# Kernel tuning notes

Measured on AMD Instinct MI355X. Metric: run time of the kernel, lower is better.

## Reference

```python
import jax, jax.numpy as jnp
from jax import lax
import numpy as np

D_MODEL = 2048
BATCH = 4
SEQ = 2048
DEPTH = 4

CHUNK = 64
Q_BLOCK = 128
MIX_W = D_MODEL // 2
N_BRANCH = 3
MLA_HEADS = 8
MLA_NOPE = 128
MLA_ROPE = 64
MLA_QK = MLA_NOPE + MLA_ROPE
MLA_V = MIX_W // MLA_HEADS
Q_LORA = D_MODEL // 4
KV_LORA = D_MODEL // 8
ROPE_THETA = 10000.0
FOX_DH = 128
FOX_HEADS = MIX_W // FOX_DH
CH_DH = 128
CH_HEADS = MIX_W // CH_DH
LEFT_CHUNKS = 8
BAND = (LEFT_CHUNKS + 1) * CHUNK
REL_CLIP = 128
N_REL = 2 * REL_CLIP + 1
MEM_LEN = 256
X_HEADS = 4
X_DH = 128
D_FF = 4 * D_MODEL
EPS = 1e-6
NEG = -1e30

SPLIT_SIZES = (Q_LORA, KV_LORA, MLA_ROPE, 3 * FOX_HEADS * FOX_DH, FOX_HEADS,
               3 * CH_HEADS * CH_DH, N_BRANCH * D_MODEL)
D_IN = sum(SPLIT_SIZES)
SPLIT_CUTS = tuple(int(c) for c in np.cumsum(SPLIT_SIZES)[:-1])


def rms_norm(x, g):
    xf = x.astype(jnp.float32)
    y = xf * lax.rsqrt(jnp.mean(xf * xf, axis=-1, keepdims=True) + EPS)
    return (y * g.astype(jnp.float32)).astype(x.dtype)


def rope_tables(seq):
    pos = jnp.arange(seq, dtype=jnp.float32)
    inv = ROPE_THETA ** (-jnp.arange(0, MLA_ROPE, 2, dtype=jnp.float32) / MLA_ROPE)
    ang = pos[:, None] * inv[None, :]
    return jnp.cos(ang), jnp.sin(ang)


def apply_rope(x, cos, sin):
    x1, x2 = jnp.split(x, 2, axis=-1)
    c = cos.astype(x.dtype)[None, :, None, :]
    s = sin.astype(x.dtype)[None, :, None, :]
    return jnp.concatenate([x1 * c - x2 * s, x1 * s + x2 * c], axis=-1)


def block_sweep_attention(q, k, v, cum=None):
    B, S, H, Dk = q.shape
    scale = Dk ** -0.5
    nq = S // Q_BLOCK
    qb = jnp.moveaxis(q.reshape(B, nq, Q_BLOCK, H, Dk), 1, 0)
    k_pos = jnp.arange(S)
    if cum is None:
        xs = (jnp.arange(nq), qb)
    else:
        cb = jnp.moveaxis(cum.reshape(B, nq, Q_BLOCK, H), 1, 0)
        cum_k = jnp.transpose(cum, (0, 2, 1))[:, :, None, :]
        xs = (jnp.arange(nq), qb, cb)

    def body(xs_):
        i, q_i = xs_[0], xs_[1]
        q_pos = i * Q_BLOCK + jnp.arange(Q_BLOCK)
        s = jnp.einsum('bqhd,bkhd->bhqk', q_i, k).astype(jnp.float32) * scale
        if cum is None:
            allowed = (k_pos // CHUNK)[None, :] <= (q_pos // CHUNK)[:, None]
        else:
            allowed = k_pos[None, :] <= q_pos[:, None]
            s = s + jnp.transpose(xs_[2], (0, 2, 1))[..., None] - cum_k
        s = jnp.where(allowed[None, None], s, NEG)
        p = jax.nn.softmax(s, axis=-1).astype(v.dtype)
        return jnp.einsum('bhqk,bkhd->bqhd', p, v)

    out = lax.map(body, xs)
    return jnp.moveaxis(out, 0, 1).reshape(B, S, H, v.shape[-1])


def mla_branch(c_q_raw, c_kv_raw, k_r_raw, g_cq, w_uq, g_ckv, w_ukv, g_qn, g_kn, cos, sin):
    B, S, _ = c_q_raw.shape
    q = (rms_norm(c_q_raw, g_cq) @ w_uq).reshape(B, S, MLA_HEADS, MLA_QK)
    kv = (rms_norm(c_kv_raw, g_ckv) @ w_ukv).reshape(B, S, MLA_HEADS, MLA_NOPE + MLA_V)
    k_nope, v = kv[..., :MLA_NOPE], kv[..., MLA_NOPE:]
    k_rope = jnp.broadcast_to(k_r_raw[:, :, None, :], (B, S, MLA_HEADS, MLA_ROPE))
    k = jnp.concatenate([k_nope, k_rope], axis=-1)
    q = rms_norm(q, g_qn)
    k = rms_norm(k, g_kn)
    q = jnp.concatenate([q[..., :MLA_NOPE], apply_rope(q[..., MLA_NOPE:], cos, sin)], axis=-1)
    k = jnp.concatenate([k[..., :MLA_NOPE], apply_rope(k[..., MLA_NOPE:], cos, sin)], axis=-1)
    o = block_sweep_attention(q, k, v)
    return o.reshape(B, S, MIX_W)


def fox_branch(qkv, f_logit, b_f, g_qn, g_kn):
    B, S, _ = qkv.shape
    qkv = qkv.reshape(B, S, 3, FOX_HEADS, FOX_DH)
    q = rms_norm(qkv[:, :, 0], g_qn)
    k = rms_norm(qkv[:, :, 1], g_kn)
    v = qkv[:, :, 2]
    log_f = jax.nn.log_sigmoid(f_logit.astype(jnp.float32) + b_f.astype(jnp.float32))
    cum = jnp.cumsum(log_f, axis=1)
    o = block_sweep_attention(q, k, v, cum)
    return o.reshape(B, S, MIX_W)


def chunk_band_branch(qkv, rel_bias, g_qn, g_kn):
    B, S, _ = qkv.shape
    n_chunks = S // CHUNK
    pad = LEFT_CHUNKS * CHUNK
    qkv = qkv.reshape(B, S, 3, CH_HEADS, CH_DH)
    q = rms_norm(qkv[:, :, 0], g_qn)
    k = rms_norm(qkv[:, :, 1], g_kn)
    v = qkv[:, :, 2]
    band_idx = (jnp.arange(n_chunks) * CHUNK)[:, None] + jnp.arange(BAND)[None, :]
    kp = jnp.pad(k, ((0, 0), (pad, 0), (0, 0), (0, 0)))
    vp = jnp.pad(v, ((0, 0), (pad, 0), (0, 0), (0, 0)))
    kb = kp[:, band_idx]
    vb = vp[:, band_idx]
    qc = q.reshape(B, n_chunks, CHUNK, CH_HEADS, CH_DH)
    s = jnp.einsum('bcqhd,bckhd->bchqk', qc, kb).astype(jnp.float32) * (CH_DH ** -0.5)
    rel = (jnp.arange(CHUNK)[:, None] + pad) - jnp.arange(BAND)[None, :]
    bias = rel_bias.astype(jnp.float32)[:, jnp.clip(rel, -REL_CLIP, REL_CLIP) + REL_CLIP]
    valid = band_idx >= pad
    s = jnp.where(valid[None, :, None, None, :], s + bias[None, None], NEG)
    p = jax.nn.softmax(s, axis=-1).astype(v.dtype)
    o = jnp.einsum('bchqk,bckhd->bcqhd', p, vb)
    return o.reshape(B, S, MIX_W)


def memory_cross_attention(h, mem_n, w_xq, w_xkv, g_qn, g_kn, w_xo):
    B, S, _ = h.shape
    M = mem_n.shape[1]
    q = rms_norm((h @ w_xq).reshape(B, S, X_HEADS, X_DH), g_qn)
    kv = (mem_n @ w_xkv).reshape(B, M, 2, X_HEADS, X_DH)
    k = rms_norm(kv[:, :, 0], g_kn)
    v = kv[:, :, 1]
    s = jnp.einsum('bshd,bmhd->bhsm', q, k).astype(jnp.float32) * (X_DH ** -0.5)
    p = jax.nn.softmax(s, axis=-1).astype(v.dtype)
    o = jnp.einsum('bhsm,bmhd->bshd', p, v).reshape(B, S, X_HEADS * X_DH)
    return o @ w_xo


def setup_inputs(seed: int = 0) -> dict:
    key = jax.random.key(seed)
    ks = jax.random.split(key, 32)
    f32 = jnp.float32

    def nrm(k, shape, scale):
        return jax.random.normal(k, shape, f32) * scale

    def gain(k, shape):
        return 1.0 + 0.02 * jax.random.normal(k, shape, f32)

    L = DEPTH
    return {
        'x': nrm(ks[0], (BATCH, SEQ, D_MODEL), 1.0),
        'mem': nrm(ks[1], (BATCH, MEM_LEN, D_MODEL), 1.0),
        'g_mix': gain(ks[2], (L, D_MODEL)),
        'w_in': nrm(ks[3], (L, D_MODEL, D_IN), D_MODEL ** -0.5),
        'g_cq': gain(ks[4], (L, Q_LORA)),
        'w_uq': nrm(ks[5], (L, Q_LORA, MLA_HEADS * MLA_QK), Q_LORA ** -0.5),
        'g_ckv': gain(ks[6], (L, KV_LORA)),
        'w_ukv': nrm(ks[7], (L, KV_LORA, MLA_HEADS * (MLA_NOPE + MLA_V)), KV_LORA ** -0.5),
        'g_mla_q': gain(ks[8], (L, MLA_QK)),
        'g_mla_k': gain(ks[9], (L, MLA_QK)),
        'b_f': 3.0 + 0.1 * jax.random.normal(ks[10], (L, FOX_HEADS), f32),
        'g_fox_q': gain(ks[11], (L, FOX_DH)),
        'g_fox_k': gain(ks[12], (L, FOX_DH)),
        'rel_bias': nrm(ks[13], (L, CH_HEADS, N_REL), 0.5),
        'g_ch_q': gain(ks[14], (L, CH_DH)),
        'g_ch_k': gain(ks[15], (L, CH_DH)),
        'w_br': nrm(ks[16], (L, N_BRANCH, MIX_W, D_MODEL), MIX_W ** -0.5),
        'w_out': nrm(ks[17], (L, D_MODEL, D_MODEL), D_MODEL ** -0.5),
        'g_cross': gain(ks[18], (L, D_MODEL)),
        'g_mem': gain(ks[19], (L, D_MODEL)),
        'w_xq': nrm(ks[20], (L, D_MODEL, X_HEADS * X_DH), D_MODEL ** -0.5),
        'w_xkv': nrm(ks[21], (L, D_MODEL, 2 * X_HEADS * X_DH), D_MODEL ** -0.5),
        'g_x_q': gain(ks[22], (L, X_DH)),
        'g_x_k': gain(ks[23], (L, X_DH)),
        'w_xo': nrm(ks[24], (L, X_HEADS * X_DH, D_MODEL), (X_HEADS * X_DH) ** -0.5),
        'g_mlp': gain(ks[25], (L, D_MODEL)),
        'w_1': nrm(ks[26], (L, D_MODEL, D_FF), D_MODEL ** -0.5),
        'w_2': nrm(ks[27], (L, D_FF, D_MODEL), D_FF ** -0.5),
    }


def reference(x, mem, g_mix, w_in, g_cq, w_uq, g_ckv, w_ukv, g_mla_q, g_mla_k, b_f,
              g_fox_q, g_fox_k, rel_bias, g_ch_q, g_ch_k, w_br, w_out, g_cross, g_mem,
              w_xq, w_xkv, g_x_q, g_x_k, w_xo, g_mlp, w_1, w_2):
    B, S, _ = x.shape
    cos, sin = rope_tables(S)
    for l in range(DEPTH):
        h = rms_norm(x, g_mix[l])
        z = h @ w_in[l]
        c_q, c_kv, k_r, fox_qkv, fox_f, ch_qkv, gate_logits = jnp.split(z, SPLIT_CUTS, axis=-1)
        y_a = mla_branch(c_q, c_kv, k_r, g_cq[l], w_uq[l], g_ckv[l], w_ukv[l],
                         g_mla_q[l], g_mla_k[l], cos, sin)
        y_b = fox_branch(fox_qkv, fox_f, b_f[l], g_fox_q[l], g_fox_k[l])
        y_c = chunk_band_branch(ch_qkv, rel_bias[l], g_ch_q[l], g_ch_k[l])
        ys = jnp.stack([y_a, y_b, y_c], axis=2)
        proj = jnp.einsum('bsnc,ncd->bsnd', ys, w_br[l])
        gates = jax.nn.sigmoid(gate_logits.astype(jnp.float32)).astype(x.dtype)
        gates = gates.reshape(B, S, N_BRANCH, D_MODEL)
        merged = jnp.einsum('bsnd,bsnd->bsd', gates, proj)
        x = x + merged @ w_out[l]
        x = x + memory_cross_attention(rms_norm(x, g_cross[l]), rms_norm(mem, g_mem[l]),
                                       w_xq[l], w_xkv[l], g_x_q[l], g_x_k[l], w_xo[l])
        hm = rms_norm(x, g_mlp[l])
        x = x + jnp.square(jax.nn.relu(hm @ w_1[l])) @ w_2[l]
    return x
```

## Files before the change

### kernel.hip

```cpp
#include <hip/hip_runtime.h>
#include <cstdio>
#include <cstdint>

#ifndef MK_PER_PHASE
#define MK_PER_PHASE 0
#endif

#ifndef ATTN_SIMPLE
#define ATTN_SIMPLE 0
#endif

namespace pg8 {
#define PG8_LAS __attribute__((address_space(3)))
typedef unsigned short bf16_t;
typedef short bf16x8 __attribute__((ext_vector_type(8)));
typedef float f32x4 __attribute__((ext_vector_type(4)));
typedef unsigned u32x4 __attribute__((ext_vector_type(4)));
constexpr int BM = 256, BK = 64, HALF = 128, HTB = HALF * BK * 2  , STAGE_BYTES = 8 * HTB, NXCD = 8, WGM = 8;

__host__ __device__ __forceinline__ int lds_byte(int r, int c) { const int st = (r >> 4) * 2 + (c >> 5), rr = r & 15, cc = c & 31, ob = rr * 64 + cc * 2; return st * 1024 + (ob ^ (((ob >> 9) & 1) << 5)); }
__host__ __device__ __forceinline__ void stage_rc(int b, int& R, int& C) { const int st = b / 1024, sb = b % 1024, swz = sb ^ (((sb >> 9) & 1) << 5); R = (st >> 1) * 16 + swz / 64; C = (st & 1) * 32 + (swz % 64) / 2; }
__host__ __device__ __forceinline__ int perm32(int rho) { const int n = rho >> 4, i = rho & 15; return 8 * (i >> 2) + 4 * n + (i & 3); }

struct Unit { int pm, pn, z; };
struct Gemm { const bf16_t* A; const bf16_t* Bt; int M, N, K; size_t zA, zB; };

struct StaticOrder {
    int nM, nN, nwg, G, c;
    __host__ __device__ void init(int M, int N, int G_, int c_) { nM = M / BM; nN = N / BM; nwg = nM * nN; G = G_; c = c_; }
    __host__ __device__ bool next(int i, Unit& u) const {
        const long L = (long)i * G + c; if (L >= nwg) return false;
        int wgid = (int)L; { const int q = nwg / NXCD, r = nwg % NXCD, xcd = wgid % NXCD, off = wgid / NXCD; wgid = (xcd < r ? xcd * (q + 1) : r * (q + 1) + (xcd - r) * q) + off; }
        const int nig = WGM * nN, gid = wgid / nig, fm = gid * WGM, gsz = (nM - fm) < WGM ? (nM - fm) : WGM;
        u.pm = fm + ((wgid % nig) % gsz); u.pn = (wgid % nig) / gsz; u.z = 0; return true;
    }
    __device__ __forceinline__ void a_ready(const Unit&) const {}
    __device__ __forceinline__ void done(const Unit&) const {}
};

template <int NZ> struct ZOrder {
    StaticOrder so;
    __host__ __device__ void init(int M, int N, int G_, int c_) { so.init(M, N, G_, c_); }
    __host__ __device__ bool next(int i, Unit& u) const { if (!so.next(i / NZ, u)) return false; u.z = i % NZ; return true; }
    __device__ __forceinline__ void a_ready(const Unit&) const {}
    __device__ __forceinline__ void done(const Unit&) const {}
};

__device__ __forceinline__ unsigned cvt_pk_bf16(float lo, float hi) { unsigned r; asm volatile("v_cvt_pk_bf16_f32 %0, %1, %2" : "=v"(r) : "v"(lo), "v"(hi)); return r; }
typedef float f32x2 __attribute__((ext_vector_type(2)));
template <class Epi, class Sched, bool ALIGN_EPI = false, bool SP2 = false>
__device__ __forceinline__ void gemm_phase(PG8_LAS unsigned char* lds, const Gemm g, const Sched& S, const Epi& E) {
    int tid_ = threadIdx.x; asm volatile("" : "+v"(tid_));
    const int tid = tid_, wid = __builtin_amdgcn_readfirstlane(tid >> 6), lane = tid & 63, wr = wid >> 2, wc = wid & 3, fr = lane & 15, fq = lane >> 4;
    const int K = g.K, nt = K / BK;
    unsigned voffA[2], voffB[2];
#pragma unroll
    for (int i = 0; i < 2; ++i) { int R, C; stage_rc(tid * 16 + i * 8192, R, C); const int Rb = Epi::PERM ? ((R & ~31) + perm32(R & 31)) : R;
        voffA[i] = (unsigned)(R * K + C) * 2u; voffB[i] = (unsigned)(Rb * K + C) * 2u; }
    const size_t kstep = (size_t)(BK * 2);
    const size_t hstep = (size_t)HALF * K * 2;
    const size_t tstep = 2 * hstep;
    const unsigned ldsw = (unsigned)wid * 1024u;
    const int aoff = lds_byte(wr * 64 + fr, fq * 8), boff = lds_byte(wc * 32 + fr, fq * 8);
#define PG8_SA(b, h) (((b) * 2 + (h)) * HTB)
#define PG8_SB(b, h) ((4 + (b) * 2 + (h)) * HTB)
#define PG8_STAGE(bufoff, gbase, voff) do { _Pragma("unroll") for (int _i = 0; _i < 2; ++_i) \
        __builtin_amdgcn_global_load_lds((const unsigned*)((const char*)(gbase) + (voff)[_i]), (PG8_LAS unsigned*)(lds + (bufoff) + ldsw + _i * 8192), 16, 0, 0); } while (0)
#define PG8_LDA(dst, b, h) do { _Pragma("unroll") for (int m = 0; m < 4; ++m) _Pragma("unroll") for (int k = 0; k < 2; ++k) dst[m][k] = *(const PG8_LAS bf16x8*)(lds + PG8_SA(b, h) + aoff + m * 2048 + k * 1024); } while (0)
#define PG8_LDB(dst, b, h) do { _Pragma("unroll") for (int n = 0; n < 2; ++n) _Pragma("unroll") for (int k = 0; k < 2; ++k) dst[n][k] = *(const PG8_LAS bf16x8*)(lds + PG8_SB(b, h) + boff + n * 2048 + k * 1024); } while (0)
#define PG8_MMA(ai, bj, At, Bt) do { __builtin_amdgcn_s_setprio(1); _Pragma("unroll") for (int m = 0; m < 4; ++m) _Pragma("unroll") for (int n = 0; n < 2; ++n) _Pragma("unroll") for (int k = 0; k < 2; ++k) \
        acc[ai][bj][m][n] = __builtin_amdgcn_mfma_f32_16x16x32_bf16(Bt[n][k], At[m][k], acc[ai][bj][m][n], 0, 0, 0); __builtin_amdgcn_s_setprio(0); } while (0)
#define PG8_WAIT_V(n) asm volatile("s_waitcnt vmcnt(" #n ")" ::: "memory")
#define PG8_WAIT_L(n) asm volatile("s_waitcnt lgkmcnt(" #n ")" ::: "memory")
#define PG8_BAR __builtin_amdgcn_s_barrier()
#define PG8_SCHED __builtin_amdgcn_sched_barrier(0)
    Unit cur, nxt; int ui = 0;
    if (!S.next(0, cur)) return;
    f32x4 acc[2][2][4][2];
#pragma unroll
    for (int a = 0; a < 2; ++a)
#pragma unroll
        for (int b = 0; b < 2; ++b)
#pragma unroll
            for (int m = 0; m < 4; ++m)
#pragma unroll
                for (int n = 0; n < 2; ++n) acc[a][b][m][n] = (f32x4){0.f, 0.f, 0.f, 0.f};
    bf16x8 At[4][2], B0[2][2], B1[2][2];
    const char* cA = (const char*)g.A + (size_t)cur.pm * tstep + (size_t)cur.z * g.zA; const char* cB = (const char*)g.Bt + (size_t)cur.pn * tstep + (size_t)cur.z * g.zB;
    S.a_ready(cur);
    if constexpr (SP2) {
        PG8_STAGE(PG8_SB(0, 0), cB, voffB); PG8_STAGE(PG8_SB(0, 1), cB + hstep, voffB); PG8_STAGE(PG8_SA(0, 0), cA, voffA); PG8_STAGE(PG8_SA(0, 1), cA + hstep, voffA);
        if (wr == 1) PG8_BAR;
        PG8_WAIT_V(2); PG8_BAR;
        PG8_STAGE(PG8_SB(1, 0), cB + kstep, voffB); PG8_STAGE(PG8_SA(1, 0), cA + kstep, voffA); PG8_STAGE(PG8_SB(1, 1), cB + hstep + kstep, voffB);
        PG8_WAIT_V(6); PG8_BAR;
    } else {
        PG8_STAGE(PG8_SB(0, 0), cB, voffB); PG8_STAGE(PG8_SA(0, 0), cA, voffA); PG8_STAGE(PG8_SB(0, 1), cB + hstep, voffB); PG8_STAGE(PG8_SA(0, 1), cA + hstep, voffA);
        if (wr == 1) PG8_BAR;
        PG8_WAIT_V(4); PG8_BAR;
        PG8_STAGE(PG8_SB(1, 0), cB + kstep, voffB); PG8_STAGE(PG8_SA(1, 0), cA + kstep, voffA); PG8_STAGE(PG8_SB(1, 1), cB + hstep + kstep, voffB);
        PG8_WAIT_V(6); PG8_BAR;
    }
    for (;;) {
        const bool has_next = S.next(ui + 1, nxt);
        const char* nA = has_next ? (const char*)g.A + (size_t)nxt.pm * tstep + (size_t)nxt.z * g.zA : cA; const char* nB = has_next ? (const char*)g.Bt + (size_t)nxt.pn * tstep + (size_t)nxt.z * g.zB : cB;
#pragma unroll 1
        for (int t = 0; t < nt; t += 2) {
            const bool last = (t == nt - 2);
            const char* a1 = cA + (size_t)(t + 1) * kstep;
            const char* a2 = last ? nA : cA + (size_t)(t + 2) * kstep; const char* b2 = last ? nB : cB + (size_t)(t + 2) * kstep;
            const char* a3 = a2 + kstep; const char* b3 = b2 + kstep;
            if (last && has_next) S.a_ready(nxt);
            if constexpr (SP2) {
            PG8_LDB(B0, 0, 0); PG8_LDB(B1, 0, 1); PG8_SCHED; PG8_LDA(At, 0, 0); PG8_STAGE(PG8_SA(1, 1), a1 + hstep, voffA);
            PG8_WAIT_V(8); PG8_WAIT_L(0); PG8_BAR; PG8_MMA(0, 0, At, B0); PG8_MMA(0, 1, At, B1); PG8_BAR; PG8_SCHED;
            PG8_LDA(At, 0, 1); PG8_STAGE(PG8_SB(0, 0), b2, voffB); PG8_STAGE(PG8_SB(0, 1), b2 + hstep, voffB); PG8_STAGE(PG8_SA(0, 0), a2, voffA);
            PG8_WAIT_V(8); PG8_WAIT_L(0); PG8_BAR; PG8_MMA(1, 0, At, B0); PG8_MMA(1, 1, At, B1); PG8_BAR; PG8_SCHED;
            PG8_LDB(B0, 1, 0); PG8_LDB(B1, 1, 1); PG8_SCHED; PG8_LDA(At, 1, 0); PG8_STAGE(PG8_SA(0, 1), a2 + hstep, voffA);
            PG8_WAIT_V(8); PG8_WAIT_L(0); PG8_BAR; PG8_MMA(0, 0, At, B0); PG8_MMA(0, 1, At, B1); PG8_BAR; PG8_SCHED;
            PG8_LDA(At, 1, 1); PG8_STAGE(PG8_SB(1, 0), b3, voffB); PG8_STAGE(PG8_SB(1, 1), b3 + hstep, voffB); PG8_STAGE(PG8_SA(1, 0), a3, voffA);
            PG8_WAIT_V(8); PG8_WAIT_L(0); PG8_BAR; PG8_MMA(1, 0, At, B0); PG8_MMA(1, 1, At, B1); PG8_BAR; PG8_SCHED;
            } else {
            PG8_LDB(B0, 0, 0); PG8_SCHED; PG8_LDA(At, 0, 0); PG8_STAGE(PG8_SA(1, 1), a1 + hstep, voffA);
            PG8_WAIT_L(8); PG8_BAR; PG8_WAIT_L(0); PG8_MMA(0, 0, At, B0); PG8_BAR; PG8_SCHED;
            PG8_LDB(B1, 0, 1); PG8_STAGE(PG8_SB(0, 0), b2, voffB);
            PG8_BAR; PG8_WAIT_L(0); PG8_MMA(0, 1, At, B1); PG8_BAR;
            PG8_LDA(At, 0, 1); PG8_STAGE(PG8_SA(0, 0), a2, voffA);
            PG8_BAR; PG8_WAIT_L(0); PG8_MMA(1, 0, At, B0); PG8_BAR; PG8_SCHED;
            PG8_STAGE(PG8_SB(0, 1), b2 + hstep, voffB);
            PG8_WAIT_V(6); PG8_BAR; PG8_MMA(1, 1, At, B1); PG8_BAR;
            PG8_LDB(B0, 1, 0); PG8_SCHED; PG8_LDA(At, 1, 0); PG8_STAGE(PG8_SA(0, 1), a2 + hstep, voffA);
            PG8_WAIT_L(8); PG8_BAR; PG8_WAIT_L(0); PG8_MMA(0, 0, At, B0); PG8_BAR; PG8_SCHED;
            PG8_LDB(B1, 1, 1); PG8_STAGE(PG8_SB(1, 0), b3, voffB);
            PG8_BAR; PG8_WAIT_L(0); PG8_MMA(0, 1, At, B1); PG8_BAR;
            PG8_LDA(At, 1, 1); PG8_STAGE(PG8_SA(1, 0), a3, voffA);
            PG8_BAR; PG8_WAIT_L(0); PG8_MMA(1, 0, At, B0); PG8_BAR; PG8_SCHED;
            PG8_STAGE(PG8_SB(1, 1), b3 + hstep, voffB);
            PG8_WAIT_V(6); PG8_BAR; PG8_MMA(1, 1, At, B1); PG8_BAR;
            }
        }
        if constexpr (ALIGN_EPI) { if (wr == 0) PG8_BAR; }
        if constexpr (!Epi::AFTER_DRAIN) { E(acc, cur, wr, wc, fr, fq); S.done(cur); }
        if (!has_next) break;
#pragma unroll
        for (int a = 0; a < 2; ++a)
#pragma unroll
            for (int b = 0; b < 2; ++b)
#pragma unroll
                for (int m = 0; m < 4; ++m)
#pragma unroll
                    for (int n = 0; n < 2; ++n) acc[a][b][m][n] = (f32x4){0.f, 0.f, 0.f, 0.f};
        cur = nxt; cA = nA; cB = nB; ++ui;
        if constexpr (ALIGN_EPI) { if (wr == 1) PG8_BAR; }
    }
    PG8_WAIT_V(0);
    if constexpr (!ALIGN_EPI) { if (wr == 0) PG8_BAR; }
    PG8_BAR;
    if constexpr (Epi::AFTER_DRAIN) { E.fused(acc, cur, wr, wc, fr, fq, lds, wid, lane); S.done(cur); }
#undef PG8_SA
#undef PG8_SB
#undef PG8_STAGE
#undef PG8_LDA
#undef PG8_LDB
#undef PG8_MMA
#undef PG8_WAIT_V
#undef PG8_WAIT_L
#undef PG8_BAR
#undef PG8_SCHED
}
}

constexpr int NBATCH = 4, SEQ = 2048, DM = 2048, T = NBATCH * SEQ, NL = 4, FF = 8192;
constexpr int NIN = 13312;
constexpr int DIN_SRC = 13128;
constexpr float EPS = 1e-6f;
enum { IX = 0, IMEM, IG_MIX, IW_IN, IG_CQ, IW_UQ, IG_CKV, IW_UKV, IG_MLAQ, IG_MLAK, IB_F, IG_FOXQ, IG_FOXK, IRELB, IG_CHQ, IG_CHK, IW_BR, IW_OUT,
       IG_CROSS, IG_MEM, IW_XQ, IW_XKV, IG_XQ, IG_XK, IW_XO, IG_MLP, IW_1, IW_2, N_IN };

constexpr size_t MiB = 1u << 20;
constexpr size_t WS_CTL = 0, CTL_ZERO_BYTES = 1 * MiB;
constexpr size_t WS_COS = 1 * MiB, WS_SIN = WS_COS + 256 * 1024, WS_RSTDMEM = WS_SIN + 256 * 1024, WS_GT = WS_RSTDMEM + 4096;
constexpr size_t WS_W = 2 * MiB;
constexpr size_t WO_IN = 0, WO_UQ = WO_IN + (size_t)NIN * 2048 * 2, WO_UKV = WO_UQ + (size_t)2048 * 512 * 2, WO_BR = WO_UKV + (size_t)2048 * 256 * 2,
                 WO_OUT = WO_BR + (size_t)3 * 2048 * 1024 * 2, WO_XQ = WO_OUT + (size_t)2048 * 2048 * 2, WO_XKV = WO_XQ + (size_t)512 * 2048 * 2,
                 WO_XO = WO_XKV + (size_t)1024 * 2048 * 2, WO_1 = WO_XO + (size_t)2048 * 512 * 2, WO_2 = WO_1 + (size_t)8192 * 2048 * 2,
                 W_LAYER = WO_2 + (size_t)2048 * 8192 * 2;
static_assert(W_LAYER == 147 * MiB, "weight map");
constexpr size_t WS_ACT = WS_W + NL * W_LAYER;
constexpr size_t WS_XB = WS_ACT, WS_CQ = WS_XB + 32 * MiB, WS_CKV = WS_CQ + 8 * MiB, WS_KR = WS_CKV + 4 * MiB, WS_SMALL = WS_KR + 2 * MiB;
constexpr size_t WS_SSQX = WS_SMALL, WS_SSQCQ = WS_SSQX + 256 * 1024, WS_SSQCKV = WS_SSQCQ + 64 * 1024, WS_SSQKR = WS_SSQCKV + 32 * 1024,
                 WS_LOGF = WS_SSQKR + 32 * 1024, WS_CUM = WS_LOGF + 256 * 1024;
constexpr size_t WS_FQ = WS_SMALL + 2 * MiB, WS_FK = WS_FQ + 16 * MiB, WS_FV = WS_FK + 16 * MiB, WS_CHQ = WS_FV + 16 * MiB, WS_CHK = WS_CHQ + 16 * MiB, WS_CHV = WS_CHK + 16 * MiB;
constexpr size_t WS_GATES = WS_CHV + 16 * MiB, WS_MQ = WS_GATES + 96 * MiB, WS_MK = WS_MQ + 24 * MiB, WS_MV = WS_MK + 24 * MiB, WS_Y = WS_MV + 16 * MiB;
constexpr size_t WS_MERGED = WS_Y + 48 * MiB, WS_XQ = WS_MERGED + 32 * MiB, WS_MEMB = WS_XQ + 8 * MiB, WS_XK = WS_MEMB + 4 * MiB, WS_XV = WS_XK + 1 * MiB, WS_OX = WS_XV + 1 * MiB;
constexpr size_t WS_H = WS_OX + 8 * MiB, WS_END = WS_H + 128 * MiB;
static_assert(WS_CUM + 256 * 1024 <= WS_FQ, "small map");

constexpr int RING_BYTES = 131072;
constexpr int ESCR_OFF = RING_BYTES, ESCR_BYTES = 16384;
constexpr int MISC_OFF = ESCR_OFF + ESCR_BYTES;
constexpr int LDS_BYTES = MISC_OFF + 1024;

#define GAS __attribute__((address_space(1)))
#define LAS __attribute__((address_space(3)))
typedef unsigned short bf16;
typedef unsigned u32x4 __attribute__((ext_vector_type(4)));
typedef unsigned u32x2 __attribute__((ext_vector_type(2)));
typedef float f32x4 __attribute__((ext_vector_type(4)));
typedef float f32x2 __attribute__((ext_vector_type(2)));
typedef GAS unsigned gu32;
#define RLX_AGENT __ATOMIC_RELAXED, __HIP_MEMORY_SCOPE_AGENT
#define LDS_WAIT() asm volatile("s_waitcnt lgkmcnt(0)" ::: "memory")
#define VM_WAIT() asm volatile("s_waitcnt vmcnt(0)" ::: "memory")
using pg8::cvt_pk_bf16;
__device__ __forceinline__ float bf_lo(unsigned w) { return __uint_as_float(w << 16); }
__device__ __forceinline__ float bf_hi(unsigned w) { return __uint_as_float(w & 0xffff0000u); }
__device__ __forceinline__ float bf2f(bf16 h) { return __uint_as_float((unsigned)h << 16); }
__device__ __forceinline__ u32x4 pack8(f32x4 a, f32x4 b) { u32x4 w; w.x = cvt_pk_bf16(a[0], a[1]); w.y = cvt_pk_bf16(a[2], a[3]); w.z = cvt_pk_bf16(b[0], b[1]); w.w = cvt_pk_bf16(b[2], b[3]); return w; }
__device__ __forceinline__ void unpack8(u32x4 w, f32x4& a, f32x4& b) { a[0] = bf_lo(w.x); a[1] = bf_hi(w.x); a[2] = bf_lo(w.y); a[3] = bf_hi(w.y); b[0] = bf_lo(w.z); b[1] = bf_hi(w.z); b[2] = bf_lo(w.w); b[3] = bf_hi(w.w); }
__device__ __forceinline__ float sumsq4(f32x4 v) { return (v[0] * v[0] + v[1] * v[1]) + (v[2] * v[2] + v[3] * v[3]); }
__device__ __forceinline__ float rsq(float x) { return __builtin_amdgcn_rsqf(x); }
__device__ __forceinline__ float sigmoidf_(float x) { return __builtin_amdgcn_rcpf(1.0f + __expf(-x)); }
__device__ __forceinline__ float log_sigmoidf_(float x) { return fminf(x, 0.f) - log1pf(expf(-fabsf(x))); }

typedef f32x4 Acc[2][2][4][2];
using pg8::Unit;
#define EPI_BAR() do { asm volatile("s_waitcnt lgkmcnt(0)" ::: "memory"); __builtin_amdgcn_s_barrier(); asm volatile("" ::: "memory"); } while (0)
template <int NB> __device__ __forceinline__ void xwave_rowsum(float (&s)[2][4][NB], LAS float* P, int wr, int wc, int fr, int fq) {
    unsigned pw = (unsigned)(uintptr_t)P + (unsigned)(((wr * 64 + fr) * NB * 4 + wc) * 4), pr = (unsigned)(uintptr_t)P + (unsigned)((wr * 64 + fr) * NB * 16);
    asm volatile("" : "+v"(pw), "+v"(pr));
#pragma unroll
    for (int ai = 0; ai < 2; ++ai)
#pragma unroll
        for (int m = 0; m < 4; ++m)
#pragma unroll
            for (int b = 0; b < NB; ++b) { float v = s[ai][m][b]; v += __shfl_xor(v, 16); v += __shfl_xor(v, 32);
                if (fq == 0) *(LAS float*)(pw + (unsigned)(((ai * 128 + m * 16) * NB + b) * 16)) = v; }
    EPI_BAR();
#pragma unroll
    for (int ai = 0; ai < 2; ++ai)
#pragma unroll
        for (int m = 0; m < 4; ++m)
#pragma unroll
            for (int b = 0; b < NB; ++b) { const f32x4 t = *(const LAS f32x4*)(pr + (unsigned)(((ai * 128 + m * 16) * NB + b) * 16)); s[ai][m][b] = (t[0] + t[1]) + (t[2] + t[3]); }
}
__device__ __forceinline__ void fresh_lane(int& fr, int& fq) { int l; asm volatile("v_mbcnt_lo_u32_b32 %0, -1, 0\n\tv_mbcnt_hi_u32_b32 %0, -1, %0" : "=v"(l)); fr = l & 15; fq = l >> 4; }
template <class V> __device__ __forceinline__ V ldg(const void* base, unsigned boff) { return *(const V*)((const char*)base + boff); }
template <class V> __device__ __forceinline__ void stg(void* base, unsigned boff, V v) { *(V*)((char*)base + boff) = v; }
__device__ __forceinline__ float sum8(f32x4 a, f32x4 b) { return ((a[0] + a[1]) + (a[2] + a[3])) + ((b[0] + b[1]) + (b[2] + b[3])); }
__device__ __forceinline__ float rstd8(const float* base, unsigned row) { return rsq(sum8(ldg<f32x4>(base, row * 32u), ldg<f32x4>(base, row * 32u + 16u)) * (1.0f / DM) + EPS); }
#define ROWG(ai, m) ((unsigned)(row0 + (ai) * 128 + (m) * 16))
#define EPI_AM _Pragma("unroll") for (int ai = 0; ai < 2; ++ai) _Pragma("unroll") for (int m = 0; m < 4; ++m) if ((__builtin_amdgcn_sched_barrier(0), true))
#define EPI_BJ _Pragma("unroll") for (int bj = 0; bj < 2; ++bj)

struct EpiInProj {
    static constexpr bool PERM = true, AFTER_DRAIN = false;
    const float* ssqx; bf16* cq; float* ssqcq; bf16* ckv; float* ssqckv; float* kr; float* ssqkr; float* logf; const float* b_f;
    bf16* hm;
    const float* gt;
    bf16* gates; LAS float* scr;
    __device__ __forceinline__ void operator()(Acc& acc, const Unit& u, int wr, int wc, int fr, int fq) const {
        fresh_lane(fr, fq);
        int row0 = u.pm * 256 + wr * 64 + fr, c8 = wc * 32 + fq * 8;
        asm volatile("" : "+v"(row0), "+v"(c8), "+v"(fq));
        const int pn = u.pn;
        EPI_AM { const float rs = rstd8(ssqx, ROWG(ai, m));
            EPI_BJ { acc[ai][bj][m][0] *= rs; acc[ai][bj][m][1] *= rs; } }
        if (pn >= 28) {
            EPI_AM { const unsigned row = ROWG(ai, m);
                EPI_BJ { f32x4 a = acc[ai][bj][m][0], b = acc[ai][bj][m][1];
#pragma unroll
                    for (int e = 0; e < 4; ++e) { a[e] = sigmoidf_(a[e]); b[e] = sigmoidf_(b[e]); }
                    stg<u32x4>(gates, row * 12288u + ((pn - 28) * 256 + bj * 128 + c8) * 2u, pack8(a, b)); } }
            return;
        }
        float s[2][4][2];
        const bool kr_tile = pn == 3;
        EPI_AM { const float s0 = sumsq4(acc[ai][0][m][0]) + sumsq4(acc[ai][0][m][1]), s1 = sumsq4(acc[ai][1][m][0]) + sumsq4(acc[ai][1][m][1]);
            s[ai][m][0] = (kr_tile && wc >= 2) ? 0.f : s0; s[ai][m][1] = kr_tile ? 0.f : s1; }
        xwave_rowsum<2>(s, scr, wr, wc, fr, fq);
        if (pn < 3) {
            EPI_AM { const unsigned row = ROWG(ai, m); const float tot = s[ai][m][0] + s[ai][m][1];
                if (wc == 0 && fq == 0) { if (pn < 2) stg<float>(ssqcq, row * 8u + pn * 4u, tot); else stg<float>(ssqckv, row * 4u, tot); }
                EPI_BJ { const u32x4 w = pack8(acc[ai][bj][m][0], acc[ai][bj][m][1]);
                    if (pn < 2) stg<u32x4>(cq, row * 1024u + (pn * 256 + bj * 128 + c8) * 2u, w); else stg<u32x4>(ckv, row * 512u + (bj * 128 + c8) * 2u, w); } }
        } else if (pn == 3) {
            EPI_AM { const unsigned row = ROWG(ai, m);
                if (wc == 0 && fq == 0) stg<float>(ssqkr, row * 4u, s[ai][m][0]);
                if (wc < 2) { stg<f32x4>(kr, row * 256u + c8 * 4u, acc[ai][0][m][0]); stg<f32x4>(kr, row * 256u + c8 * 4u + 16u, acc[ai][0][m][1]); }
                if (wc == 2 && fq == 0) { f32x4 a = acc[ai][0][m][0], b = acc[ai][0][m][1]; const f32x4 b0 = *(const f32x4*)b_f, b1 = *(const f32x4*)(b_f + 4);
#pragma unroll
                    for (int e = 0; e < 4; ++e) { a[e] = log_sigmoidf_(a[e] + b0[e]); b[e] = log_sigmoidf_(b[e] + b1[e]); }
                    stg<f32x4>(logf, row * 32u, a); stg<f32x4>(logf, row * 32u + 16u, b); } }
        } else {
            const int t = pn - 4, seg = t >> 2, hp = t & 3; const bool isv = seg == 2 || seg == 5;
            const f32x4 g0 = ldg<f32x4>(gt, (seg * 128 + c8) * 4u), g1 = ldg<f32x4>(gt, (seg * 128 + c8) * 4u + 16u);
            bf16* dst = hm + (size_t)seg * (8u << 20);
            EPI_AM { const unsigned row = ROWG(ai, m), b = row >> 11, sp = row & 2047u;
                EPI_BJ { const float rh = isv ? 1.0f : rsq(s[ai][m][bj] * (1.0f / 128.0f) + EPS); const unsigned head = hp * 2 + bj;
                    stg<u32x4>(dst, (((b * 8u + head) * SEQ + sp) * 128u + c8) * 2u, pack8(acc[ai][bj][m][0] * rh * g0, acc[ai][bj][m][1] * rh * g1)); } }
        }
    }
};

struct EpiQUp {
    static constexpr bool PERM = true, AFTER_DRAIN = false;
    const float* ssqcq; const float* gq; const float* cosT; const float* sinT; bf16* mq; LAS float* scr;
    __device__ __forceinline__ void operator()(Acc& acc, const Unit& u, int wr, int wc, int fr, int fq) const {
        fresh_lane(fr, fq);
        int row0 = u.pm * 256 + wr * 64 + fr, c8 = wc * 32 + fq * 8;
        asm volatile("" : "+v"(row0), "+v"(c8), "+v"(fq));
        const unsigned head = u.pn;
        float s[2][4][1];
        EPI_AM { const f32x2 p = ldg<f32x2>(ssqcq, ROWG(ai, m) * 8u); const float rs = rsq((p[0] + p[1]) * (1.0f / 512.0f) + EPS);
            EPI_BJ { acc[ai][bj][m][0] *= rs; acc[ai][bj][m][1] *= rs; }
            s[ai][m][0] = (sumsq4(acc[ai][0][m][0]) + sumsq4(acc[ai][0][m][1])) + (sumsq4(acc[ai][1][m][0]) + sumsq4(acc[ai][1][m][1])); }
        xwave_rowsum<1>(s, scr, wr, wc, fr, fq);
        const f32x4 g0 = ldg<f32x4>(gq, c8 * 4u), g1 = ldg<f32x4>(gq, c8 * 4u + 16u);
        const unsigned gi = 4 * (wc & 1) + fq;
        const f32x4 gr1 = ldg<f32x4>(gq, (128 + 4 * gi) * 4u), gr2 = ldg<f32x4>(gq, (160 + 4 * gi) * 4u);
        EPI_AM { const unsigned row = ROWG(ai, m), b = row >> 11, sp = row & 2047u; const float rq = rsq(s[ai][m][0] * (1.0f / 192.0f) + EPS);
            const unsigned d = ((b * 8u + head) * SEQ + sp) * 384u;
            stg<u32x4>(mq, d + c8 * 2u, pack8(acc[ai][0][m][0] * rq * g0, acc[ai][0][m][1] * rq * g1));
            if (wc < 2) { const f32x4 x1 = acc[ai][1][m][0] * rq * gr1, x2 = acc[ai][1][m][1] * rq * gr2;
                const f32x4 c = ldg<f32x4>(cosT, (sp * 32u + 4 * gi) * 4u), sn = ldg<f32x4>(sinT, (sp * 32u + 4 * gi) * 4u);
                stg<u32x4>(mq, d + (128 + 8 * gi) * 2u, pack8(x1 * c - x2 * sn, x1 * sn + x2 * c)); } }
    }
};

struct EpiKvUp {
    static constexpr bool PERM = true, AFTER_DRAIN = false;
    const float* ssqckv; const float* ssqkr; const float* kr; const float* gk; const float* cosT; const float* sinT; bf16* mk; bf16* mv; LAS float* scr;
    __device__ __forceinline__ void operator()(Acc& acc, const Unit& u, int wr, int wc, int fr, int fq) const {
        fresh_lane(fr, fq);
        int row0 = u.pm * 256 + wr * 64 + fr, c8 = wc * 32 + fq * 8;
        asm volatile("" : "+v"(row0), "+v"(c8), "+v"(fq));
        const unsigned head = u.pn;
        float s[2][4][1];
        EPI_AM { const float rs = rsq(ldg<float>(ssqckv, ROWG(ai, m) * 4u) * (1.0f / 256.0f) + EPS);
            EPI_BJ { acc[ai][bj][m][0] *= rs; acc[ai][bj][m][1] *= rs; }
            s[ai][m][0] = sumsq4(acc[ai][0][m][0]) + sumsq4(acc[ai][0][m][1]); }
        xwave_rowsum<1>(s, scr, wr, wc, fr, fq);
        const f32x4 g0 = ldg<f32x4>(gk, c8 * 4u), g1 = ldg<f32x4>(gk, c8 * 4u + 16u);
        const unsigned qi = 4 * wc + fq, i0 = 2 * qi;
        const f32x2 gr1 = ldg<f32x2>(gk, (128 + i0) * 4u), gr2 = ldg<f32x2>(gk, (160 + i0) * 4u);
        const unsigned slot = 128 + 8 * (qi >> 1) + 2 * (qi & 1);
        EPI_AM { const unsigned row = ROWG(ai, m), b = row >> 11, sp = row & 2047u; const float rk = rsq((s[ai][m][0] + ldg<float>(ssqkr, row * 4u)) * (1.0f / 192.0f) + EPS);
            const unsigned tok = (b * 8u + head) * SEQ + sp, dk = tok * 384u;
            stg<u32x4>(mk, dk + c8 * 2u, pack8(acc[ai][0][m][0] * rk * g0, acc[ai][0][m][1] * rk * g1));
            stg<u32x4>(mv, tok * 256u + c8 * 2u, pack8(acc[ai][1][m][0], acc[ai][1][m][1]));
            const f32x2 x1 = ldg<f32x2>(kr, row * 256u + i0 * 4u) * rk * gr1, x2 = ldg<f32x2>(kr, row * 256u + (32 + i0) * 4u) * rk * gr2;
            const f32x2 c = ldg<f32x2>(cosT, (sp * 32u + i0) * 4u), sn = ldg<f32x2>(sinT, (sp * 32u + i0) * 4u);
            const f32x2 o1 = x1 * c - x2 * sn, o2 = x1 * sn + x2 * c;
            stg<unsigned>(mk, dk + slot * 2u, cvt_pk_bf16(o1[0], o1[1])); stg<unsigned>(mk, dk + (slot + 4) * 2u, cvt_pk_bf16(o2[0], o2[1])); }
    }
};

struct EpiBr {
    static constexpr bool PERM = true, AFTER_DRAIN = false;
    const bf16* gates; bf16* merged;
    __device__ __forceinline__ void operator()(Acc& acc, const Unit& u, int wr, int wc, int fr, int fq) const {
        fresh_lane(fr, fq);
        int row0 = u.pm * 256 + wr * 64 + fr, c8 = wc * 32 + fq * 8;
        asm volatile("" : "+v"(row0), "+v"(c8));
        const unsigned z = u.z;
        EPI_AM { const unsigned row = ROWG(ai, m);
            EPI_BJ { const unsigned col = u.pn * 256 + bj * 128 + c8;
                f32x4 ga, gb; unpack8(ldg<u32x4>(gates, row * 12288u + (z * 2048u + col) * 2u), ga, gb);
                f32x4 a = acc[ai][bj][m][0] * ga, b = acc[ai][bj][m][1] * gb;
                const unsigned d = row * 4096u + col * 2u;
                if (z > 0) { f32x4 pa, pb; unpack8(ldg<u32x4>(merged, d), pa, pb); a += pa; b += pb; }
                stg<u32x4>(merged, d, pack8(a, b)); } }
    }
};

struct EpiResid {
    static constexpr bool PERM = false, AFTER_DRAIN = false;
    const float* xin; float* xout; bf16* xb; float* ssqx; LAS float* scr;
    __device__ __forceinline__ void operator()(Acc& acc, const Unit& u, int wr, int wc, int fr, int fq) const {
        fresh_lane(fr, fq);
        int row0 = u.pm * 256 + wr * 64 + fr, c4 = wc * 32 + fq * 4;
        asm volatile("" : "+v"(row0), "+v"(c4), "+v"(fq));
        float s[2][4][1];
        EPI_AM { const unsigned row = ROWG(ai, m); float q = 0.f;
            EPI_BJ {
#pragma unroll
                for (int n = 0; n < 2; ++n) { const unsigned e = row * 2048u + u.pn * 256 + bj * 128 + n * 16 + c4;
                    const f32x4 v = ldg<f32x4>(xin, e * 4u) + acc[ai][bj][m][n];
                    stg<f32x4>(xout, e * 4u, v); q += sumsq4(v);
                    u32x2 w; w.x = cvt_pk_bf16(v[0], v[1]); w.y = cvt_pk_bf16(v[2], v[3]); stg<u32x2>(xb, e * 2u, w); } }
            s[ai][m][0] = q; }
        xwave_rowsum<1>(s, scr, wr, wc, fr, fq);
        if (wc == 0 && fq == 0) { EPI_AM { stg<float>(ssqx, ROWG(ai, m) * 32u + u.pn * 4u, s[ai][m][0]); } }
    }
};

struct EpiHeadNorm {
    static constexpr bool PERM = true, AFTER_DRAIN = false;
    const float* ssq8;
    const float* rstd1;
    const float* gg; bf16* dk; bf16* dv; int nk_tiles, rows_per_b, lg_rows_per_b; LAS float* scr;
    __device__ __forceinline__ void operator()(Acc& acc, const Unit& u, int wr, int wc, int fr, int fq) const {
        fresh_lane(fr, fq);
        int row0 = u.pm * 256 + wr * 64 + fr, c8 = wc * 32 + fq * 8;
        asm volatile("" : "+v"(row0), "+v"(c8), "+v"(fq));
        const int pn = u.pn;
        EPI_AM { const unsigned row = ROWG(ai, m); const float rs = ssq8 ? rstd8(ssq8, row) : ldg<float>(rstd1, row * 4u);
            EPI_BJ { acc[ai][bj][m][0] *= rs; acc[ai][bj][m][1] *= rs; } }
        const bool isk = pn < nk_tiles;
        if (isk) {
            float s[2][4][2];
            EPI_AM { EPI_BJ { s[ai][m][bj] = sumsq4(acc[ai][bj][m][0]) + sumsq4(acc[ai][bj][m][1]); } }
            xwave_rowsum<2>(s, scr, wr, wc, fr, fq);
            const f32x4 g0 = ldg<f32x4>(gg, c8 * 4u), g1 = ldg<f32x4>(gg, c8 * 4u + 16u);
            EPI_AM { EPI_BJ { const float rh = rsq(s[ai][m][bj] * (1.0f / 128.0f) + EPS); acc[ai][bj][m][0] = acc[ai][bj][m][0] * rh * g0; acc[ai][bj][m][1] = acc[ai][bj][m][1] * rh * g1; } }
        }
        bf16* dst = isk ? dk : dv; const unsigned hp = isk ? pn : pn - nk_tiles;
        EPI_AM { const unsigned row = ROWG(ai, m), b = row >> lg_rows_per_b, sp = row & (unsigned)(rows_per_b - 1);
            EPI_BJ { const unsigned head = hp * 2 + bj; stg<u32x4>(dst, (((b * 4u + head) * rows_per_b + sp) * 128u + c8) * 2u, pack8(acc[ai][bj][m][0], acc[ai][bj][m][1])); } }
    }
};

struct EpiMlp1 {
    static constexpr bool PERM = true, AFTER_DRAIN = false;
    const float* ssqx; bf16* h;
    __device__ __forceinline__ void operator()(Acc& acc, const Unit& u, int wr, int wc, int fr, int fq) const {
        fresh_lane(fr, fq);
        int row0 = u.pm * 256 + wr * 64 + fr, c8 = wc * 32 + fq * 8;
        asm volatile("" : "+v"(row0), "+v"(c8));
        EPI_AM { const unsigned row = ROWG(ai, m); const float rs = rstd8(ssqx, row);
            EPI_BJ { f32x4 a = acc[ai][bj][m][0] * rs, b = acc[ai][bj][m][1] * rs;
#pragma unroll
                for (int e = 0; e < 4; ++e) { a[e] = fmaxf(a[e], 0.f); a[e] *= a[e]; b[e] = fmaxf(b[e], 0.f); b[e] *= b[e]; }
                stg<u32x4>(h, row * 16384u + (u.pn * 256 + bj * 128 + c8) * 2u, pack8(a, b)); } }
    }
};

namespace att {
typedef short bf16x8 __attribute__((ext_vector_type(8)));
typedef short s16x4 __attribute__((ext_vector_type(4)));
typedef float f32x16 __attribute__((ext_vector_type(16)));
constexpr int NW = 8, QBLK = 32, KVBLK = 64, QB = NW * QBLK, DV = 128;
constexpr int SHM_V = KVBLK * DV * 2;
constexpr float SQRT_D = 11.313708498984761f;
template <int MODE> struct Cfg { static constexpr int DK = MODE == 0 ? 192 : 128, SHM_K = KVBLK * DK * 2, NQF = DK / 16;
    static constexpr int OFF_K = 2 * SHM_V, OFF_WS = OFF_K + 2 * SHM_K, OFF_CK = OFF_WS + NW * 64 * 4, OFF_EXT = OFF_CK + 2 * 64 * 4, LDS_BYTES = OFF_EXT + 256 * 4;
    static constexpr bool SK = MODE != 3; };
static_assert(Cfg<0>::LDS_BYTES <= RING_BYTES, "attention LDS");
#define SBAR() __builtin_amdgcn_sched_barrier(0)
template <int DK> __device__ __forceinline__ int kswz(int row, int colB) { return row * (DK * 2) + (colB ^ ((row & 7) << 4)); }
__device__ __forceinline__ int v_st(int k, int c) { const int kk = (k & ~0xC) | ((k & 4) << 1) | ((k & 8) >> 1); return ((kk >> 3) * 4 + (c >> 5)) * 512 + ((kk & 7) * 32 + (c & 31)) * 2; }
__device__ __forceinline__ int v_rd_base(int lane) { return ((lane & 3) << 3) | (((lane >> 2) & 3) << 6) | (((lane >> 4) & 1) << 5) | (((lane >> 5) & 1) << 8); }
constexpr int v_rd_off(int d0, int ks, int half) { return d0 * 512 + ks * 4096 + half * 2048; }
__device__ __forceinline__ int crow(int r, int hi) { return (r & 3) + 8 * (r >> 2) + 4 * hi; }
__device__ __forceinline__ unsigned cvtpk(float lo, float hi) { unsigned r; asm volatile("v_cvt_pk_bf16_f32 %0, %1, %2" : "=v"(r) : "v"(lo), "v"(hi)); return r; }
__device__ __forceinline__ bf16x8 load8(const bf16* p) { return *reinterpret_cast<const bf16x8*>(p); }
__device__ __forceinline__ void mask_tile(f32x16& p0, f32x16& p1, int dq) {
    const float NEG = -__builtin_inff();
#pragma unroll
    for (int r = 0; r < 16; ++r) { const int c = (r & 3) + 8 * (r >> 2); if (dq - c < 0) p0[r] = NEG; if (dq - c - 32 < 0) p1[r] = NEG; }
}
template <int MODE> __device__ __forceinline__ void partialSM(f32x16& p0, f32x16& p1, float& m_reg, float& mn, float& alpha) {
    constexpr float SCALE = MODE == 0 ? 0.07216878364870322f : 0.08838834764831845f, THR = 8.f;
    float pmax = p0[0]; for (int r = 1; r < 16; ++r) pmax = fmaxf(pmax, p0[r]); for (int r = 0; r < 16; ++r) pmax = fmaxf(pmax, p1[r]);
    { auto rr = __builtin_amdgcn_permlane32_swap(__float_as_uint(pmax), __float_as_uint(pmax), false, false);
      pmax = fmaxf(__uint_as_float(rr[0]), __uint_as_float(rr[1])); }
    constexpr float C2 = 1.4426950408889634f * SCALE;
    if (__builtin_expect(__all((pmax - m_reg) * SCALE <= THR), 1)) { mn = m_reg; alpha = 1.f; }
    else { mn = fmaxf(m_reg, pmax); alpha = __builtin_amdgcn_exp2f((m_reg - mn) * C2); m_reg = mn; }
    const float mnL = -mn * C2;
    for (int r = 0; r < 16; ++r) p0[r] = fmaf(p0[r], C2, mnL); for (int r = 0; r < 16; ++r) p1[r] = fmaf(p1[r], C2, mnL);
    for (int r = 0; r < 16; ++r) p0[r] = __builtin_amdgcn_exp2f(p0[r]);
}
__device__ __forceinline__ void finishSM(f32x16& p0, f32x16& p1, float alpha, float& l_reg, bf16x8& pa0, bf16x8& pa1, bf16x8& pa2, bf16x8& pa3) {
    for (int r = 0; r < 16; ++r) p1[r] = __builtin_amdgcn_exp2f(p1[r]);
    float ps = 0; for (int r = 0; r < 16; ++r) ps += p0[r]; for (int r = 0; r < 16; ++r) ps += p1[r];
    { auto rr = __builtin_amdgcn_permlane32_swap(__float_as_uint(ps), __float_as_uint(ps), false, false);
      ps = __uint_as_float(rr[0]) + __uint_as_float(rr[1]); }
    l_reg = l_reg * alpha + ps;
#define PK4(P, B_, OUT) do { unsigned a0 = cvtpk(P[B_+0], P[B_+1]), a1 = cvtpk(P[B_+2], P[B_+3]);                          \
        unsigned b0 = cvtpk(P[B_+4], P[B_+5]), b1 = cvtpk(P[B_+6], P[B_+7]);                                             \
        auto r0 = __builtin_amdgcn_permlane32_swap(a0, b0, false, false); auto r1 = __builtin_amdgcn_permlane32_swap(a1, b1, false, false); \
        u32x4 w = {r0[0], r1[0], r0[1], r1[1]}; OUT = *reinterpret_cast<bf16x8*>(&w); } while (0)
    PK4(p0, 0, pa0); PK4(p0, 8, pa1); PK4(p1, 0, pa2); PK4(p1, 8, pa3);
#undef PK4
}
template <int MODE, int KB>
__device__ __forceinline__ void qkt(f32x16& p0, f32x16& p1, const char* K_lds, int r32, int hi, const bf16x8* qr, bool act) {
    constexpr int DK = Cfg<MODE>::DK, SHM_K = Cfg<MODE>::SHM_K;
    if (Cfg<MODE>::SK && !act) { const float NEG = -__builtin_inff();
#pragma unroll
        for (int r = 0; r < 16; ++r) { p0[r] = NEG; p1[r] = NEG; } return; }
    const char* kb[4];
#pragma unroll
    for (int dd = 0; dd < 4; ++dd) kb[dd] = K_lds + KB * SHM_K + kswz<DK>(r32, (dd * 16 + hi * 8) * 2);
#pragma unroll
    for (int d0 = 0; d0 < DK / 16; ++d0) { const char* a = kb[d0 & 3] + (d0 >> 2) * 128;
        bf16x8 b0 = *reinterpret_cast<const bf16x8*>(a);
        bf16x8 b1 = *reinterpret_cast<const bf16x8*>(a + 32 * DK * 2);
        p0 = __builtin_amdgcn_mfma_f32_32x32x16_bf16(b0, qr[d0], p0, 0, 0, 0);
        p1 = __builtin_amdgcn_mfma_f32_32x32x16_bf16(b1, qr[d0], p1, 0, 0, 0); }
}
template <int VB, bool SK>
__device__ __forceinline__ void pv_tile(f32x16* o, int vb0, bf16x8 pa0, bf16x8 pa1, bf16x8 pa2, bf16x8 pa3, bool act) {
    if (SK && !act) return;
#define TRRD(dst, off) asm volatile("ds_read_b64_tr_b16 %0, %1 offset:%2" : "=&v"(dst) : "v"(vb0), "i"(off) : "memory")
#define PV_D0(d0) do { s16x4 l0, l1, l2, l3, h0, h1, h2, h3; constexpr int b_ = VB * SHM_V + v_rd_off(d0, 0, 0); \
        TRRD(l0, b_); TRRD(h0, b_ + 2048); TRRD(l1, b_ + 4096); TRRD(h1, b_ + 6144); TRRD(l2, b_ + 8192); TRRD(h2, b_ + 10240); TRRD(l3, b_ + 12288); TRRD(h3, b_ + 14336); \
        asm volatile("s_waitcnt lgkmcnt(0)" ::: "memory"); SBAR();   \
        o[d0] = __builtin_amdgcn_mfma_f32_32x32x16_bf16(pa0, (bf16x8){l0[0], l0[1], l0[2], l0[3], h0[0], h0[1], h0[2], h0[3]}, o[d0], 0, 0, 0);   \
        o[d0] = __builtin_amdgcn_mfma_f32_32x32x16_bf16(pa1, (bf16x8){l1[0], l1[1], l1[2], l1[3], h1[0], h1[1], h1[2], h1[3]}, o[d0], 0, 0, 0);   \
        o[d0] = __builtin_amdgcn_mfma_f32_32x32x16_bf16(pa2, (bf16x8){l2[0], l2[1], l2[2], l2[3], h2[0], h2[1], h2[2], h2[3]}, o[d0], 0, 0, 0);   \
        o[d0] = __builtin_amdgcn_mfma_f32_32x32x16_bf16(pa3, (bf16x8){l3[0], l3[1], l3[2], l3[3], h3[0], h3[1], h3[2], h3[3]}, o[d0], 0, 0, 0); } while (0)
    PV_D0(0); PV_D0(1); PV_D0(2); PV_D0(3);
#undef PV_D0
#undef TRRD
}

struct Blk { const bf16* Q; const bf16* K; const bf16* V; bf16* O; int P0, ldo; const float* cum; const float* relb; };
template <int MODE> struct Stage { bf16x8 st_v0, st_v1, st_k0, st_k1, st_k2; float st_c; };
template <int MODE> __device__ __forceinline__ int blk_jlo(int P0) { return MODE == 2 ? (P0 >= 512 ? (P0 - 512) / KVBLK : 0) : 0; }
template <int MODE> __device__ __forceinline__ int blk_jhi(int P0, int skv) { return MODE == 3 ? skv / KVBLK : (P0 + QB - 1) / KVBLK + 1; }
#define VMW() asm volatile("s_waitcnt vmcnt(0)" ::: "memory")
#define KROW(p, k0, rr) ((p) + (size_t)((k0) + (rr)) * DK + sc)
#define VROW(p, k0, rr) ((p) + (size_t)((k0) + (rr)) * DV + sc)
#define SLOAD_H(B_, k0) do { S.st_v0 = load8(VROW((B_).V, k0, sr)); S.st_v1 = load8(VROW((B_).V, k0, 32 + sr));              \
                         S.st_k0 = load8(KROW((B_).K, k0, sr)); S.st_k1 = load8(KROW((B_).K, k0, 32 + sr));              \
                         if constexpr (MODE == 0) S.st_k2 = load8((B_).K + (size_t)((k0) + (tid >> 3)) * DK + 128 + (tid & 7) * 8);   \
                         if constexpr (MODE == 1) { if (tid < 64) S.st_c = (B_).cum[(k0) + tid] * SQRT_D; } } while (0)
#define SWRITE_HK(bf) do { *(bf16x8*)(K_lds + (bf) * SHM_K + kws) = S.st_k0; *(bf16x8*)(K_lds + (bf) * SHM_K + kws + 32 * DK * 2) = S.st_k1; \
                           if constexpr (MODE == 0) *(bf16x8*)(K_lds + (bf) * SHM_K + kws2) = S.st_k2;     \
                           if constexpr (MODE == 1) { if (tid < 64) ck_l[(bf) * 64 + tid] = S.st_c; } } while (0)
#define SWRITE_HV(bf) do { *(bf16x8*)(V_lds + (bf) * SHM_V + vst0) = S.st_v0; *(bf16x8*)(V_lds + (bf) * SHM_V + vst1) = S.st_v1; } while (0)
#define SWRITE_H(bf) do { SWRITE_HV(bf); SWRITE_HK(bf); } while (0)
template <int MODE>
__device__ __forceinline__ void attn_block(const Blk& cur, int skv, char* lds) {
    constexpr int DK = Cfg<MODE>::DK, SHM_K = Cfg<MODE>::SHM_K, NQF = Cfg<MODE>::NQF; constexpr bool SK = Cfg<MODE>::SK;
    int tid_ = threadIdx.x; asm volatile("" : "+v"(tid_));
    const int tid = tid_, wid = __builtin_amdgcn_readfirstlane(tid >> 6), lane = tid & 63, r32 = lane & 31, hi = lane >> 5;
    const int j_lo = blk_jlo<MODE>(cur.P0), j_hi = blk_jhi<MODE>(cur.P0, skv);
    const int NT = j_hi - j_lo;
    const int qlo = cur.P0 + wid * QBLK, qm = qlo + r32 - 4 * hi;
    const int cq = qlo >> 6;
    char* V_lds = lds; char* K_lds = lds + Cfg<MODE>::OFF_K;
    float* ws = (float*)(lds + Cfg<MODE>::OFF_WS) + wid * 64; float* li_l = ws, * al_l = ws + 32;
    float* ck_l = (float*)(lds + Cfg<MODE>::OFF_CK); const float* ext_l = (const float*)(lds + Cfg<MODE>::OFF_EXT); (void)ck_l; (void)ext_l; (void)qm; (void)cq;
    float m_reg = -1e30f, l_reg = 0; f32x16 o[4] = {};
    const int sr = tid >> 4, sc = (tid & 15) * 8, vst0 = v_st(sr, sc), vst1 = v_st(32 + sr, sc), kws = kswz<DK>(sr, sc * 2), kws2 = kswz<DK>(tid >> 3, (128 + (tid & 7) * 8) * 2); (void)kws2;
    const int vb0 = (int)(uintptr_t)V_lds + v_rd_base(lane);
    float cqs = 0.f; if constexpr (MODE == 1) cqs = cur.cum[qlo + r32] * SQRT_D;
    const int extb = (qlo & 63) + r32 - 4 * hi + 4; (void)extb; (void)cqs;
    Stage<MODE> S; bf16x8 qr[NQF];
#define RESC(a) do { if (__any((a) < 1.f)) { if (hi == 0) al_l[r32] = (a); asm volatile("s_waitcnt lgkmcnt(0)" ::: "memory");              \
                     for (int d_ = 0; d_ < 4; ++d_) for (int r = 0; r < 16; ++r) o[d_][r] *= al_l[crow(r, hi)]; } } while (0)
#define KBASE(t) ((j_lo + (t)) * KVBLK)
#define ACT(t) (MODE == 0 ? (j_lo + (t)) <= cq : MODE == 1 ? KBASE(t) <= qlo + QBLK - 1 : MODE == 2 ? ((j_lo + (t)) <= cq && (j_lo + (t)) + 8 >= cq) : true)
#define MASKT(P0_, P1_, t) do { if constexpr (MODE == 1) { const int kb_ = KBASE(t); if (ACT(t) && kb_ + KVBLK - 1 > qlo) mask_tile(P0_, P1_, qm - kb_); } } while (0)
#define INITP(PX0, PX1, t, KB) do { if constexpr (MODE == 0 || MODE == 3) { PX0 = f32x16{}; PX1 = f32x16{}; }                                  \
        else if constexpr (MODE == 1) { _Pragma("unroll") for (int g_ = 0; g_ < 4; ++g_) { const f32x4 c0_ = *(const f32x4*)(ck_l + (KB) * 64 + 8 * g_ + 4 * hi), c1_ = *(const f32x4*)(ck_l + (KB) * 64 + 32 + 8 * g_ + 4 * hi); \
              _Pragma("unroll") for (int e_ = 0; e_ < 4; ++e_) { PX0[4 * g_ + e_] = cqs - c0_[e_]; PX1[4 * g_ + e_] = cqs - c1_[e_]; } } }          \
        else { const int d_ = cq - (j_lo + (t)); if (d_ >= 3 || d_ < 0) { const float cf_ = ext_l[191]; _Pragma("unroll") for (int r = 0; r < 16; ++r) { PX0[r] = cf_; PX1[r] = cf_; } }   \
               else { const float* eb_ = ext_l + 64 * d_ + extb; _Pragma("unroll") for (int r = 0; r < 16; ++r) { PX0[r] = eb_[59 - ((r & 3) + 8 * (r >> 2))]; PX1[r] = eb_[27 - ((r & 3) + 8 * (r >> 2))]; } } } } while (0)
#pragma unroll
    for (int d0 = 0; d0 < NQF; ++d0) qr[d0] = load8(cur.Q + (size_t)(wid * QBLK + r32) * DK + d0 * 16 + hi * 8);
    SLOAD_H(cur, KBASE(0));
    if constexpr (MODE == 2) { if (tid < 256) { int rel = tid - 63; rel = rel > 128 ? 128 : rel; ((float*)(lds + Cfg<MODE>::OFF_EXT))[tid] = cur.relb[rel + 128] * SQRT_D; } }
    VMW(); SWRITE_H(0); SBAR();
    if (NT > 1) SLOAD_H(cur, KBASE(1));
    __syncthreads();
#define STEP(t, B_) do { f32x16 p0, p1; float mn, al; bf16x8 pa0, pa1, pa2, pa3;                                                        \
        INITP(p0, p1, t, B_); qkt<MODE, B_>(p0, p1, K_lds, r32, hi, qr, ACT(t));                                              \
        MASKT(p0, p1, t); partialSM<MODE>(p0, p1, m_reg, mn, al); RESC(al); finishSM(p0, p1, al, l_reg, pa0, pa1, pa2, pa3); SBAR();   \
        if ((t) + 1 < NT) { VMW(); SWRITE_H(1 - (B_)); SBAR(); }                                                              \
        pv_tile<B_, SK>(o, vb0, pa0, pa1, pa2, pa3, ACT(t)); SBAR();                                                          \
        if ((t) + 2 < NT) { SLOAD_H(cur, KBASE((t) + 2)); SBAR(); }                                                           \
        __syncthreads(); } while (0)
    for (int t = 0; t < NT; t += 2) { STEP(t, 0); if (t + 1 < NT) STEP(t + 1, 1); }
    if (hi == 0) li_l[r32] = l_reg; asm volatile("s_waitcnt lgkmcnt(0)" ::: "memory");
    float rli[16];
#pragma unroll
    for (int r = 0; r < 16; ++r) rli[r] = __builtin_amdgcn_rcpf(li_l[crow(r, hi)]);
    bf16* Ow = cur.O + (size_t)(wid * QBLK) * cur.ldo;
#pragma unroll
    for (int r = 0; r < 16; ++r) { const int orow = crow(r, hi);
#pragma unroll
        for (int d0 = 0; d0 < 4; ++d0) { const float v = o[d0][r] * rli[r];
            const float vn = __shfl_xor(v, 1);
            if ((r32 & 1) == 0) *(unsigned*)(Ow + (size_t)orow * cur.ldo + d0 * 32 + r32) = cvtpk(v, vn); } }
    __syncthreads();
#undef RESC
#undef KBASE
#undef ACT
#undef MASKT
#undef INITP
#undef STEP
}
#undef KROW
#undef VROW
#undef VMW
#undef SLOAD_H
#undef SWRITE_HK
#undef SWRITE_HV
#undef SWRITE_H
#undef SBAR
}

#define XB_TMO      128
#define XB_XCNT(j)  (256  + 64 * (j))
#define XB_XSUB(j)  (1280 + 64 * (j))
#define XB_XGEN(j)  (2304 + 64 * (j))
#define XB_TOP      3328
#define XB_TOPGEN   3392
#define XCD_BAR_WORDS 3456
#define XB_SPIN_CAP (1u << 18)
__device__ __forceinline__ unsigned xb_ld(unsigned* p)              { return __hip_atomic_load(p, __ATOMIC_RELAXED, __HIP_MEMORY_SCOPE_AGENT); }
__device__ __forceinline__ unsigned xb_add(unsigned* p, unsigned v) { return __hip_atomic_fetch_add(p, v, __ATOMIC_RELAXED, __HIP_MEMORY_SCOPE_AGENT); }
__device__ __forceinline__ unsigned xb_xcc_id() { return (unsigned)__builtin_amdgcn_s_getreg((3 << 11) | 20) & 0xFu; }
#define XB_SPIN(cond, bar) do { unsigned _sp = 0; while (cond) { __builtin_amdgcn_s_sleep(1); \
    if ((++_sp & 255u) == 0u) { if (xb_ld(&(bar)[XB_TMO])) break; if (_sp > XB_SPIN_CAP) { atomicAdd(&(bar)[XB_TMO], 1u); break; } } } } while (0)
struct XcdBarrier { unsigned* bar; unsigned x; volatile LAS unsigned* st; };
__device__ __forceinline__ XcdBarrier xcd_barrier_post(unsigned* bar, volatile LAS unsigned* st) {
    XcdBarrier b; b.bar = bar; b.x = xb_xcc_id(); b.st = st;
    if (threadIdx.x == 0) (void)xb_add(&bar[XB_XCNT(b.x)], 1u);
    return b;
}
__device__ __forceinline__ void xcd_barrier_complete(unsigned* bar, unsigned x, unsigned& nloc, unsigned& nx) {
    const unsigned G = gridDim.x * gridDim.y * gridDim.z;
    unsigned sum, cnt, mine, sp = 0u;
    for (;;) {
        sum = 0u; cnt = 0u; mine = 0u;
#pragma unroll
        for (unsigned j = 0; j < 16; ++j) { const unsigned c = xb_ld(&bar[XB_XCNT(j)]); sum += c; cnt += (c > 0u) ? 1u : 0u; mine = (j == x) ? c : mine; }
        if (sum == G) break;
        __builtin_amdgcn_s_sleep(1);
        if ((++sp & 255u) == 0u) { if (xb_ld(&bar[XB_TMO])) break; if (sp > XB_SPIN_CAP) { atomicAdd(&bar[XB_TMO], 1u); break; } }
    }
    nloc = mine > 0u ? mine : 1u; nx = cnt > 0u ? cnt : 1u;
}
__device__ __forceinline__ void xcd_barrier(const XcdBarrier& b) {
    asm volatile("s_waitcnt vmcnt(0)" ::: "memory");
    __syncthreads();
    if (threadIdx.x == 0) {
        unsigned* bar = b.bar;
        __builtin_amdgcn_s_waitcnt(0);
        unsigned nloc = b.st[0], nx = b.st[1];
        if (nloc == 0u) { xcd_barrier_complete(bar, b.x, nloc, nx); b.st[0] = nloc; b.st[1] = nx; }
        const unsigned old = xb_add(&bar[XB_XSUB(b.x)], 1u);
        const unsigned gen = old / nloc;
        if (old + 1u == (gen + 1u) * nloc) {
            __builtin_amdgcn_fence(__ATOMIC_RELEASE, "agent");
            asm volatile("s_waitcnt vmcnt(0)" ::: "memory");
            const unsigned og = xb_add(&bar[XB_TOP], 1u);
            const unsigned tg = og / nx;
            if (og + 1u == (tg + 1u) * nx) xb_add(&bar[XB_TOPGEN], 1u);
            else XB_SPIN(xb_ld(&bar[XB_TOPGEN]) == tg, bar);
            __builtin_amdgcn_fence(__ATOMIC_ACQUIRE, "agent");
            xb_add(&bar[XB_XGEN(b.x)], 1u);
            asm volatile("s_waitcnt vmcnt(0)" ::: "memory");
        } else {
            XB_SPIN(xb_ld(&bar[XB_XGEN(b.x)]) == gen, bar);
            __builtin_amdgcn_fence(__ATOMIC_ACQUIRE, "agent");
            asm volatile("s_waitcnt vmcnt(0)" ::: "memory");
        }
    }
    __syncthreads();
}

constexpr int NWAVES = 8;
__device__ __forceinline__ float wave_sum(float v) {
#pragma unroll
    for (int o = 1; o < 64; o <<= 1) v += __shfl_xor(v, o);
    return v;
}
__device__ __forceinline__ int colmap_inproj(int n) { if (n < 832) return n; if (n < 840) return 3904 + (n - 832); if (n < 1024) return -1; if (n < 4096) return n - 192; return n - 184; }
__device__ __forceinline__ int colmap_uq(int n) { const int h = n >> 8, j = n & 255; if (j < 128) return h * 192 + j; if (j >= 192) return -1;
    const int p = j - 128, g = p >> 3, w = p & 7; return h * 192 + 128 + (w < 4 ? 4 * g + w : 32 + 4 * g + (w - 4)); }
template <int MAP> __device__ __forceinline__ void transpose_item(const float* W, int K, int Nsrc, const float* gk, bf16* WT, int nblk, LAS float* scr, int item, int lane) {
    const int kb = item / nblk, nb = item % nblk, k0 = 64 * kb, n0 = 64 * nb;
    const int krow = lane >> 4, nq = lane & 15, nd = n0 + 4 * nq; const int ns = MAP == 0 ? nd : MAP == 1 ? colmap_inproj(nd) : colmap_uq(nd);
    f32x4 v[16];
#pragma unroll
    for (int i = 0; i < 16; ++i) { v[i] = (f32x4){0.f, 0.f, 0.f, 0.f}; if (ns >= 0) v[i] = *(const f32x4*)(W + (size_t)(k0 + 4 * i + krow) * Nsrc + ns); }
#pragma unroll
    for (int i = 0; i < 16; ++i) { const int kk = 4 * i + krow; f32x4 t = v[i]; if (gk) t = t * gk[k0 + kk];
        LAS float* p = scr + kk * 65 + 4 * nq; p[0] = t[0]; p[1] = t[1]; p[2] = t[2]; p[3] = t[3]; }
    LDS_WAIT(); asm volatile("" ::: "memory");
    const int c = lane & 7;
#pragma unroll
    for (int j = 0; j < 8; ++j) { const int n = (lane >> 3) + 8 * j; const LAS float* s = scr + (8 * c) * 65 + n;
        u32x4 o; o.x = cvt_pk_bf16(s[0 * 65], s[1 * 65]); o.y = cvt_pk_bf16(s[2 * 65], s[3 * 65]); o.z = cvt_pk_bf16(s[4 * 65], s[5 * 65]); o.w = cvt_pk_bf16(s[6 * 65], s[7 * 65]);
        *(u32x4*)(WT + (size_t)(n0 + n) * K + k0 + 8 * c) = o; }
    LDS_WAIT(); asm volatile("" ::: "memory");
}
__device__ __forceinline__ float row_to_bf16(const float* xrow, bf16* orow, int lane) {
    f32x4 v[8]; float s = 0.f;
#pragma unroll
    for (int j = 0; j < 8; ++j) { v[j] = ((const f32x4*)xrow)[lane + 64 * j]; s += sumsq4(v[j]); }
#pragma unroll
    for (int j = 0; j < 8; ++j) { u32x2 w; w.x = cvt_pk_bf16(v[j][0], v[j][1]); w.y = cvt_pk_bf16(v[j][2], v[j][3]); ((u32x2*)orow)[lane + 64 * j] = w; }
    return wave_sum(s);
}

struct Args { const float* in[N_IN]; float* out; unsigned char* ws; int g_lo, g_hi; };
constexpr size_t in_stride(int k) {
    return k == IG_MIX ? 2048 : k == IW_IN ? (size_t)2048 * DIN_SRC : k == IG_CQ ? 512 : k == IW_UQ ? (size_t)512 * 1536 : k == IG_CKV ? 256 : k == IW_UKV ? (size_t)256 * 2048 :
           k == IG_MLAQ ? 192 : k == IG_MLAK ? 192 : k == IB_F ? 8 : k == IG_FOXQ ? 128 : k == IG_FOXK ? 128 : k == IRELB ? 8 * 257 : k == IG_CHQ ? 128 : k == IG_CHK ? 128 :
           k == IW_BR ? (size_t)3 * 1024 * 2048 : k == IW_OUT ? (size_t)2048 * 2048 : k == IG_CROSS ? 2048 : k == IG_MEM ? 2048 : k == IW_XQ ? (size_t)2048 * 512 :
           k == IW_XKV ? (size_t)2048 * 1024 : k == IG_XQ ? 128 : k == IG_XK ? 128 : k == IW_XO ? (size_t)512 * 2048 : k == IG_MLP ? 2048 : k == IW_1 ? (size_t)2048 * 8192 :
           k == IW_2 ? (size_t)8192 * 2048 : 0;
}
#define LIN(k, l) (args.in[k] + (size_t)(l) * in_stride(k))

__device__ __forceinline__ void prologue(const Args& args, LAS unsigned char* lds, int lane, int wave) {
    unsigned char* ws = args.ws;
    LAS float* scr = (LAS float*)(lds + wave * 16640);
    const int gw = blockIdx.x * NWAVES + wave, NGW = gridDim.x * NWAVES;
    constexpr int I_IN = (2048 / 64) * (NIN / 64), I_UQ = (512 / 64) * (2048 / 64), I_UKV = (256 / 64) * (2048 / 64), I_BR1 = (1024 / 64) * (2048 / 64), I_OUT = (2048 / 64) * (2048 / 64),
                  I_XQ = (2048 / 64) * (512 / 64), I_XKV = (2048 / 64) * (1024 / 64), I_XO = (512 / 64) * (2048 / 64), I_1 = (2048 / 64) * (8192 / 64), I_2 = (8192 / 64) * (2048 / 64);
    constexpr int I_LAYER = I_IN + I_UQ + I_UKV + 3 * I_BR1 + I_OUT + I_XQ + I_XKV + I_XO + I_1 + I_2;
    for (int it = gw; it < NL * I_LAYER; it += NGW) {
        const int l = it / I_LAYER; int r = it % I_LAYER;
        unsigned char* wl = ws + WS_W + (size_t)l * W_LAYER;
        if (r < I_IN) { transpose_item<1>(LIN(IW_IN, l), 2048, DIN_SRC, LIN(IG_MIX, l), (bf16*)(wl + WO_IN), NIN / 64, scr, r, lane); continue; } r -= I_IN;
        if (r < I_UQ) { transpose_item<2>(LIN(IW_UQ, l), 512, 1536, LIN(IG_CQ, l), (bf16*)(wl + WO_UQ), 2048 / 64, scr, r, lane); continue; } r -= I_UQ;
        if (r < I_UKV) { transpose_item<0>(LIN(IW_UKV, l), 256, 2048, LIN(IG_CKV, l), (bf16*)(wl + WO_UKV), 2048 / 64, scr, r, lane); continue; } r -= I_UKV;
        if (r < 3 * I_BR1) { const int z = r / I_BR1; transpose_item<0>(LIN(IW_BR, l) + (size_t)z * 1024 * 2048, 1024, 2048, nullptr, (bf16*)(wl + WO_BR) + (size_t)z * 2048 * 1024, 2048 / 64, scr, r % I_BR1, lane); continue; } r -= 3 * I_BR1;
        if (r < I_OUT) { transpose_item<0>(LIN(IW_OUT, l), 2048, 2048, nullptr, (bf16*)(wl + WO_OUT), 2048 / 64, scr, r, lane); continue; } r -= I_OUT;
        if (r < I_XQ) { transpose_item<0>(LIN(IW_XQ, l), 2048, 512, LIN(IG_CROSS, l), (bf16*)(wl + WO_XQ), 512 / 64, scr, r, lane); continue; } r -= I_XQ;
        if (r < I_XKV) { transpose_item<0>(LIN(IW_XKV, l), 2048, 1024, LIN(IG_MEM, l), (bf16*)(wl + WO_XKV), 1024 / 64, scr, r, lane); continue; } r -= I_XKV;
        if (r < I_XO) { transpose_item<0>(LIN(IW_XO, l), 512, 2048, nullptr, (bf16*)(wl + WO_XO), 2048 / 64, scr, r, lane); continue; } r -= I_XO;
        if (r < I_1) { transpose_item<0>(LIN(IW_1, l), 2048, 8192, LIN(IG_MLP, l), (bf16*)(wl + WO_1), 8192 / 64, scr, r, lane); continue; } r -= I_1;
        transpose_item<0>(LIN(IW_2, l), 8192, 2048, nullptr, (bf16*)(wl + WO_2), 2048 / 64, scr, r, lane);
    }
    for (int m = gw; m < T; m += NGW) { const float s = row_to_bf16(args.in[IX] + (size_t)m * DM, (bf16*)(ws + WS_XB) + (size_t)m * DM, lane);
        if (lane < 8) ((float*)(ws + WS_SSQX))[(size_t)m * 8 + lane] = lane == 0 ? s : 0.f; }
    for (int m = gw; m < NBATCH * 256; m += NGW) { const float s = row_to_bf16(args.in[IMEM] + (size_t)m * DM, (bf16*)(ws + WS_MEMB) + (size_t)m * DM, lane);
        if (lane == 0) ((float*)(ws + WS_RSTDMEM))[m] = rsq(s * (1.0f / DM) + EPS); }
    for (int e = gw * 64 + lane; e < NL * 768; e += NGW * 64) { const int l = e / 768, k = (e % 768) >> 7, c = e & 127;
        ((float*)(ws + WS_GT))[e] = k == 0 ? LIN(IG_FOXQ, l)[c] : k == 1 ? LIN(IG_FOXK, l)[c] : k == 3 ? LIN(IG_CHQ, l)[c] : k == 4 ? LIN(IG_CHK, l)[c] : 1.0f; }
    for (int e = gw * 64 + lane; e < SEQ * 32; e += NGW * 64) { const int pos = e >> 5, i = e & 31;
        const float inv = exp2f(-(float)i * (13.287712379549449f / 32.0f)); const float ang = (float)pos * inv;
        ((float*)(ws + WS_COS))[e] = cosf(ang); ((float*)(ws + WS_SIN))[e] = sinf(ang); }
}

__device__ __forceinline__ void cumsum_phase(const float* logf, float* cum, int lane, int wave) {
    const int gw = blockIdx.x * NWAVES + wave;
    if (gw >= NBATCH * 8) return;
    const int b = gw >> 3, h = gw & 7;
    float v[32]; float run = 0.f;
#pragma unroll
    for (int j = 0; j < 32; ++j) { run += logf[((size_t)b * SEQ + lane * 32 + j) * 8 + h]; v[j] = run; }
    float incl = run;
#pragma unroll
    for (int o = 1; o < 64; o <<= 1) { const float t = __shfl_up(incl, o); if (lane >= o) incl += t; }
    const float excl = incl - run;
#pragma unroll
    for (int j = 0; j < 32; ++j) cum[((size_t)b * 8 + h) * SEQ + lane * 32 + j] = v[j] + excl;
}

struct AttnS { const bf16* Q; const bf16* K; const bf16* V; bf16* O; int mode, DK, NH, SK, ldo; const float* cum; const float* relb; };
__device__ __forceinline__ void attn_simple_unit(const AttnS& A, int b, int h, int qt, LAS unsigned char* lds, int tid) {
    const int DK = A.DK, DKP = DK + 1, KP = DK + 2;
    LAS float* qs = (LAS float*)lds;
    LAS bf16* Ks = (LAS bf16*)(lds + 64 * 193 * 4);
    LAS bf16* Vs = (LAS bf16*)(lds + 64 * 193 * 4 + 64 * 194 * 2);
    LAS float* Ps = (LAS float*)(lds + 64 * 193 * 4 + 64 * 194 * 2 + 64 * 130 * 2);
    const int r = tid >> 3, sub = tid & 7;
    const float scale = rsqrtf((float)DK);
    const size_t qbase = ((size_t)(b * A.NH + h) * SEQ + qt * 64) * DK, kvbase = (size_t)(b * A.NH + h) * A.SK;
    __syncthreads();
    for (int e = tid; e < 64 * DK; e += 512) { const int rr = e / DK, d = e % DK; qs[rr * DKP + d] = bf2f(A.Q[qbase + e]) * scale; }
    const int qpos = qt * 64 + r;
    float m_run = -3.0e38f, l_run = 0.f; float o[16];
#pragma unroll
    for (int d = 0; d < 16; ++d) o[d] = 0.f;
    int j_lo = 0, j_hi = qt + 1;
    if (A.mode == 2) j_lo = qt > 8 ? qt - 8 : 0;
    if (A.mode == 3) { j_lo = 0; j_hi = A.SK / 64; }
    const float cq = A.mode == 1 ? A.cum[(size_t)(b * 8 + h) * SEQ + qpos] : 0.f;
    for (int j = j_lo; j < j_hi; ++j) {
        __syncthreads();
        for (int e = tid; e < 64 * DK; e += 512) { const int kk = e / DK, d = e % DK; Ks[kk * KP + d] = A.K[(kvbase + j * 64 + kk) * DK + d]; }
        for (int e = tid; e < 64 * 128; e += 512) { const int kk = e >> 7, d = e & 127; Vs[kk * 130 + d] = A.V[(kvbase + j * 64 + kk) * 128 + d]; }
        __syncthreads();
        float sc[8]; float tmax = -3.0e38f;
#pragma unroll
        for (int kk = 0; kk < 8; ++kk) { const int key = sub + 8 * kk; float s = 0.f;
            for (int d = 0; d < DK; d += 2) { const unsigned w = *(const LAS unsigned*)(Ks + key * KP + d); s += qs[r * DKP + d] * bf_lo(w) + qs[r * DKP + d + 1] * bf_hi(w); }
            const int kpos = j * 64 + key; bool ok = true;
            if (A.mode == 1) { ok = kpos <= qpos; s += cq - A.cum[(size_t)(b * 8 + h) * SEQ + kpos]; }
            if (A.mode == 2) { int rel = qpos - kpos; rel = rel < -128 ? -128 : rel > 128 ? 128 : rel; s += A.relb[h * 257 + rel + 128]; }
            s = ok ? s : -1.0e30f; sc[kk] = s; tmax = fmaxf(tmax, s); }
        tmax = fmaxf(tmax, __shfl_xor(tmax, 1)); tmax = fmaxf(tmax, __shfl_xor(tmax, 2)); tmax = fmaxf(tmax, __shfl_xor(tmax, 4));
        const float m_new = fmaxf(m_run, tmax), alpha = __expf(m_run - m_new); float ps = 0.f;
#pragma unroll
        for (int kk = 0; kk < 8; ++kk) { const float p = __expf(sc[kk] - m_new); ps += p; Ps[r * 65 + sub + 8 * kk] = p; }
        ps += __shfl_xor(ps, 1); ps += __shfl_xor(ps, 2); ps += __shfl_xor(ps, 4);
        l_run = l_run * alpha + ps; m_run = m_new;
        __syncthreads();
#pragma unroll
        for (int d = 0; d < 16; ++d) o[d] *= alpha;
        for (int key = 0; key < 64; ++key) { const float p = Ps[r * 65 + key];
#pragma unroll
            for (int d = 0; d < 16; d += 2) { const unsigned w = *(const LAS unsigned*)(Vs + key * 130 + sub * 16 + d); o[d] += p * bf_lo(w); o[d + 1] += p * bf_hi(w); } }
    }
    const float il = 1.0f / l_run;
    bf16* op = A.O + (size_t)(b * SEQ + qt * 64 + r) * A.ldo + h * 128 + sub * 16;
    u32x4 w0, w1; w0.x = cvt_pk_bf16(o[0] * il, o[1] * il); w0.y = cvt_pk_bf16(o[2] * il, o[3] * il); w0.z = cvt_pk_bf16(o[4] * il, o[5] * il); w0.w = cvt_pk_bf16(o[6] * il, o[7] * il);
    w1.x = cvt_pk_bf16(o[8] * il, o[9] * il); w1.y = cvt_pk_bf16(o[10] * il, o[11] * il); w1.z = cvt_pk_bf16(o[12] * il, o[13] * il); w1.w = cvt_pk_bf16(o[14] * il, o[15] * il);
    *(u32x4*)op = w0; *(u32x4*)(op + 8) = w1;
}

constexpr int NPH = 10;
constexpr int NPHASE = 1 + NL * NPH;
__global__ void __launch_bounds__(NWAVES * 64, 2) fwd_kernel(Args args) {
    extern __shared__ __attribute__((aligned(16))) unsigned char lds_raw[];
    LAS unsigned char* lds = (LAS unsigned char*)lds_raw;
    volatile LAS unsigned* MISC = (volatile LAS unsigned*)(lds + MISC_OFF);
    const int tid0 = threadIdx.x, wave = __builtin_amdgcn_readfirstlane(tid0 >> 6);
    const int G = gridDim.x, bx = blockIdx.x, vcu = (G % 8 == 0) ? (bx % 8) * (G / 8) + bx / 8 : bx;
    unsigned char* const ws0 = args.ws;
    unsigned* ctl = (unsigned*)(ws0 + WS_CTL);
    for (int u = tid0; u < 256; u += NWAVES * 64) MISC[u] = 0u;
    __syncthreads();
#if MK_PER_PHASE
#define SEAM(g) do { } while (0)
#else
    XcdBarrier bar = xcd_barrier_post(ctl + 4096, MISC + 8);
#define SEAM(g) do { if ((g) + 1 < g_hi) xcd_barrier(bar); } while (0)
#endif
    const int g_lo = args.g_lo, g_hi = args.g_hi;
#ifndef PH_MASK
#define PH_MASK 0x7ff
#endif
#define IN(g) (g_lo <= (g) && (g) < g_hi)
#ifndef REP_PH
#define REP_PH -1
#endif
#ifndef REP_N
#define REP_N 1
#endif
#define REPS(p) for (int rep_ = 0; rep_ < ((p) == REP_PH ? REP_N : 1); ++rep_)
    LAS float* escr = (LAS float*)(lds + ESCR_OFF);

    if ((PH_MASK & 1) && IN(0)) { REPS(0) { prologue(args, lds, tid0 & 63, wave); if (REP_PH == 0) __syncthreads(); } SEAM(0); }

#define OPAQUE_PTRS() size_t zoff_ = 0; asm volatile("" : "+s"(zoff_)); unsigned char* ws = ws0 + zoff_;     \
    int tid = tid0; asm volatile("" : "+v"(tid)); const int lane = tid & 63; (void)lane; unsigned char* wl = ws + WS_W + (size_t)l * W_LAYER; float* ssqx = (float*)(ws + WS_SSQX); bf16* xb = (bf16*)(ws + WS_XB); \
    const float* cosT = (const float*)(ws + WS_COS); const float* sinT = (const float*)(ws + WS_SIN); (void)wl; (void)ssqx; (void)xb; (void)cosT; (void)sinT
    for (int l = 0; l < NL; ++l) {
        const int gb = 1 + l * NPH;
        if ((PH_MASK & 2) && IN(gb + 0)) REPS(1) {
            OPAQUE_PTRS();
            pg8::Gemm g{xb, (const bf16*)(wl + WO_IN), T, NIN, 2048, 0, 0}; pg8::StaticOrder S; S.init(T, NIN, G, bx);
            EpiInProj E{ssqx, (bf16*)(ws + WS_CQ), (float*)(ws + WS_SSQCQ), (bf16*)(ws + WS_CKV), (float*)(ws + WS_SSQCKV), (float*)(ws + WS_KR), (float*)(ws + WS_SSQKR),
                        (float*)(ws + WS_LOGF), LIN(IB_F, l), (bf16*)(ws + WS_FQ), (const float*)(ws + WS_GT) + l * 768, (bf16*)(ws + WS_GATES), escr};
            pg8::gemm_phase<EpiInProj, pg8::StaticOrder, true, true>(lds, g, S, E);
            SEAM(gb + 0);
        }
        if ((PH_MASK & 4) && IN(gb + 1)) REPS(2) {
            OPAQUE_PTRS();
#ifndef P1MASK
#define P1MASK 7
#endif
            if (P1MASK & 1) { pg8::Gemm g{(const bf16*)(ws + WS_CQ), (const bf16*)(wl + WO_UQ), T, 2048, 512, 0, 0}; pg8::StaticOrder S; S.init(T, 2048, G, bx);
              EpiQUp E{(const float*)(ws + WS_SSQCQ), LIN(IG_MLAQ, l), cosT, sinT, (bf16*)(ws + WS_MQ), escr};
              pg8::gemm_phase<EpiQUp, pg8::StaticOrder, true, true>(lds, g, S, E); }
            if (P1MASK & 2) { pg8::Gemm g{(const bf16*)(ws + WS_CKV), (const bf16*)(wl + WO_UKV), T, 2048, 256, 0, 0}; pg8::StaticOrder S; S.init(T, 2048, G, bx);
              EpiKvUp E{(const float*)(ws + WS_SSQCKV), (const float*)(ws + WS_SSQKR), (const float*)(ws + WS_KR), LIN(IG_MLAK, l), cosT, sinT, (bf16*)(ws + WS_MK), (bf16*)(ws + WS_MV), escr + 2048};
              pg8::gemm_phase<EpiKvUp, pg8::StaticOrder, true, true>(lds, g, S, E); }
            if (P1MASK & 4) cumsum_phase((const float*)(ws + WS_LOGF), (float*)(ws + WS_CUM), lane, wave);
            SEAM(gb + 1);
        }
        if ((PH_MASK & 8) && IN(gb + 2)) REPS(3) {
            OPAQUE_PTRS();
#if ATTN_SIMPLE
            for (int it = bx; it < 3 * NBATCH * 8 * 32; it += G) {
                const int br = it / (NBATCH * 8 * 32), r = it % (NBATCH * 8 * 32), b = r / (8 * 32), h = (r / 32) % 8, qt = 31 - (r % 32);
                AttnS A;
                if (br == 0) A = AttnS{(const bf16*)(ws + WS_MQ), (const bf16*)(ws + WS_MK), (const bf16*)(ws + WS_MV), (bf16*)(ws + WS_Y), 0, 192, 8, SEQ, 1024, nullptr, nullptr};
                else if (br == 1) A = AttnS{(const bf16*)(ws + WS_FQ), (const bf16*)(ws + WS_FK), (const bf16*)(ws + WS_FV), (bf16*)(ws + WS_Y) + (size_t)T * 1024, 1, 128, 8, SEQ, 1024, (const float*)(ws + WS_CUM), nullptr};
                else A = AttnS{(const bf16*)(ws + WS_CHQ), (const bf16*)(ws + WS_CHK), (const bf16*)(ws + WS_CHV), (bf16*)(ws + WS_Y) + (size_t)2 * T * 1024, 2, 128, 8, SEQ, 1024, nullptr, LIN(IRELB, l)};
                attn_simple_unit(A, b, h, qt, lds, tid);
            }
#else
            for (int c = vcu; c < 256; c += G) {
                const int bh = c >> 3, q = c & 7, b = bh >> 3, h = bh & 7;
#ifndef A2MASK
#define A2MASK 7
#endif
                if (A2MASK & 1) { const int qb = q; const att::Blk k{(const bf16*)(ws + WS_MQ) + ((size_t)bh * SEQ + qb * 256) * 192, (const bf16*)(ws + WS_MK) + (size_t)bh * SEQ * 192, (const bf16*)(ws + WS_MV) + (size_t)bh * SEQ * 128,
                      (bf16*)(ws + WS_Y) + ((size_t)b * SEQ + qb * 256) * 1024 + h * 128, qb * 256, 1024, nullptr, nullptr};
                  att::attn_block<0>(k, SEQ, (char*)lds_raw); }
                if (A2MASK & 2) { const int qb = 7 - q; const att::Blk k{(const bf16*)(ws + WS_FQ) + ((size_t)bh * SEQ + qb * 256) * 128, (const bf16*)(ws + WS_FK) + (size_t)bh * SEQ * 128, (const bf16*)(ws + WS_FV) + (size_t)bh * SEQ * 128,
                      (bf16*)(ws + WS_Y) + (size_t)T * 1024 + ((size_t)b * SEQ + qb * 256) * 1024 + h * 128, qb * 256, 1024, (const float*)(ws + WS_CUM) + (size_t)bh * SEQ, nullptr};
                  att::attn_block<1>(k, SEQ, (char*)lds_raw); }
                if (A2MASK & 4) { const int qb = q == 7 ? 0 : q == 6 ? 1 : 7 - q; const att::Blk k{(const bf16*)(ws + WS_CHQ) + ((size_t)bh * SEQ + qb * 256) * 128, (const bf16*)(ws + WS_CHK) + (size_t)bh * SEQ * 128, (const bf16*)(ws + WS_CHV) + (size_t)bh * SEQ * 128,
                      (bf16*)(ws + WS_Y) + (size_t)2 * T * 1024 + ((size_t)b * SEQ + qb * 256) * 1024 + h * 128, qb * 256, 1024, nullptr, LIN(IRELB, l) + h * 257};
                  att::attn_block<2>(k, SEQ, (char*)lds_raw); }
            }
#endif
            __syncthreads();
            SEAM(gb + 2);
        }
        if ((PH_MASK & 16) && IN(gb + 3)) REPS(4) {
            OPAQUE_PTRS();
            pg8::Gemm g{(const bf16*)(ws + WS_Y), (const bf16*)(wl + WO_BR), T, 2048, 1024, (size_t)T * 1024 * 2, (size_t)2048 * 1024 * 2}; pg8::ZOrder<3> S; S.init(T, 2048, G, bx);
            EpiBr E{(const bf16*)(ws + WS_GATES), (bf16*)(ws + WS_MERGED)};
            pg8::gemm_phase<EpiBr, pg8::ZOrder<3>, true, true>(lds, g, S, E);
            SEAM(gb + 3);
        }
        if ((PH_MASK & 32) && IN(gb + 4)) REPS(5) {
            OPAQUE_PTRS();
            pg8::Gemm g{(const bf16*)(ws + WS_MERGED), (const bf16*)(wl + WO_OUT), T, 2048, 2048, 0, 0}; pg8::StaticOrder S; S.init(T, 2048, G, bx);
            EpiResid E{l == 0 ? args.in[IX] : args.out, args.out, xb, ssqx, escr};
            pg8::gemm_phase<EpiResid, pg8::StaticOrder, true, true>(lds, g, S, E);
            SEAM(gb + 4);
        }
        if ((PH_MASK & 64) && IN(gb + 5)) REPS(6) {
            OPAQUE_PTRS();
            { pg8::Gemm g{xb, (const bf16*)(wl + WO_XQ), T, 512, 2048, 0, 0}; pg8::StaticOrder S; S.init(T, 512, G, bx);
              EpiHeadNorm E{ssqx, nullptr, LIN(IG_XQ, l), (bf16*)(ws + WS_XQ), nullptr, 2, SEQ, 11, escr};
              pg8::gemm_phase<EpiHeadNorm, pg8::StaticOrder, true, true>(lds, g, S, E); }
            { pg8::Gemm g{(const bf16*)(ws + WS_MEMB), (const bf16*)(wl + WO_XKV), NBATCH * 256, 1024, 2048, 0, 0}; pg8::StaticOrder S; S.init(NBATCH * 256, 1024, G, (bx + G - 64) % G);
              EpiHeadNorm E{nullptr, (const float*)(ws + WS_RSTDMEM), LIN(IG_XK, l), (bf16*)(ws + WS_XK), (bf16*)(ws + WS_XV), 2, 256, 8, escr + 2048};
              pg8::gemm_phase<EpiHeadNorm, pg8::StaticOrder, true, true>(lds, g, S, E); }
            SEAM(gb + 5);
        }
        if ((PH_MASK & 128) && IN(gb + 6)) REPS(7) {
            OPAQUE_PTRS();
#if ATTN_SIMPLE
            for (int it = bx; it < NBATCH * 4 * 32; it += G) {
                const int b = it / (4 * 32), h = (it / 32) % 4, qt = it % 32;
                const AttnS A{(const bf16*)(ws + WS_XQ), (const bf16*)(ws + WS_XK), (const bf16*)(ws + WS_XV), (bf16*)(ws + WS_OX), 3, 128, 4, 256, 512, nullptr, nullptr};
                attn_simple_unit(A, b, h, qt, lds, tid);
            }
#else
            for (int c = vcu; c < 128; c += G) {
                const int bh = c >> 3, qb = c & 7, b = bh >> 2, h = bh & 3;
                const att::Blk k{(const bf16*)(ws + WS_XQ) + ((size_t)bh * SEQ + qb * 256) * 128, (const bf16*)(ws + WS_XK) + (size_t)bh * 256 * 128, (const bf16*)(ws + WS_XV) + (size_t)bh * 256 * 128,
                    (bf16*)(ws + WS_OX) + ((size_t)b * SEQ + qb * 256) * 512 + h * 128, qb * 256, 512, nullptr, nullptr};
                att::attn_block<3>(k, 256, (char*)lds_raw);
            }
#endif
            __syncthreads();
            SEAM(gb + 6);
        }
        if ((PH_MASK & 256) && IN(gb + 7)) REPS(8) {
            OPAQUE_PTRS();
            pg8::Gemm g{(const bf16*)(ws + WS_OX), (const bf16*)(wl + WO_XO), T, 2048, 512, 0, 0}; pg8::StaticOrder S; S.init(T, 2048, G, bx);
            EpiResid E{args.out, args.out, xb, ssqx, escr};
            pg8::gemm_phase<EpiResid, pg8::StaticOrder, true, true>(lds, g, S, E);
            SEAM(gb + 7);
        }
        if ((PH_MASK & 512) && IN(gb + 8)) REPS(9) {
            OPAQUE_PTRS();
            pg8::Gemm g{xb, (const bf16*)(wl + WO_1), T, FF, 2048, 0, 0}; pg8::StaticOrder S; S.init(T, FF, G, bx);
            EpiMlp1 E{ssqx, (bf16*)(ws + WS_H)};
            pg8::gemm_phase<EpiMlp1, pg8::StaticOrder, true, true>(lds, g, S, E);
            SEAM(gb + 8);
        }
        if ((PH_MASK & 1024) && IN(gb + 9)) REPS(10) {
            OPAQUE_PTRS();
            pg8::Gemm g{(const bf16*)(ws + WS_H), (const bf16*)(wl + WO_2), T, 2048, FF, 0, 0}; pg8::StaticOrder S; S.init(T, 2048, G, bx);
            EpiResid E{args.out, args.out, xb, ssqx, escr};
            pg8::gemm_phase<EpiResid, pg8::StaticOrder, true, true>(lds, g, S, E);
            SEAM(gb + 9);
        }
    }
#undef IN
#undef SEAM
}

extern "C" void kernel_launch(void* const* d_in, const int* in_sizes, int n_in, void* d_out, int out_size, void* d_ws, size_t ws_size, hipStream_t stream) {
    static int grid = 0;
    if (grid == 0) {
        if (n_in != N_IN || in_sizes[0] != T * DM || out_size != T * DM || ws_size < WS_END) { fprintf(stderr, "kernel_launch: unexpected shapes (n_in %d, in0 %d, out %d, ws %zu < %zu)\n", n_in, n_in > 0 ? in_sizes[0] : -1, out_size, ws_size, (size_t)WS_END); grid = -1; return; }
        int dev = 0, cus = 0, per_cu = 0;
        if (hipGetDevice(&dev) != hipSuccess || hipDeviceGetAttribute(&cus, hipDeviceAttributeMultiprocessorCount, dev) != hipSuccess) { grid = -1; return; }
        if (hipFuncSetAttribute((const void*)fwd_kernel, hipFuncAttributeMaxDynamicSharedMemorySize, LDS_BYTES) != hipSuccess) { fprintf(stderr, "kernel_launch: hipFuncSetAttribute failed\n"); grid = -1; return; }
        if (hipOccupancyMaxActiveBlocksPerMultiprocessor(&per_cu, (const void*)fwd_kernel, NWAVES * 64, LDS_BYTES) != hipSuccess || per_cu < 1) fprintf(stderr, "kernel_launch: occupancy query reports %d\n", per_cu);
        (void)hipGetLastError();
        grid = cus;
    }
    if (grid < 0) return;
    if (hipMemsetAsync((char*)d_ws + WS_CTL, 0, CTL_ZERO_BYTES, stream) != hipSuccess) return;
    Args a{};
    for (int i = 0; i < N_IN; ++i) a.in[i] = (const float*)d_in[i];
    a.out = (float*)d_out; a.ws = (unsigned char*)d_ws;
#if MK_PER_PHASE
    for (int g = 0; g < NPHASE; ++g) { a.g_lo = g; a.g_hi = g + 1; hipLaunchKernelGGL(fwd_kernel, dim3(grid), dim3(NWAVES * 64), LDS_BYTES, stream, a); }
#else
    a.g_lo = 0; a.g_hi = NPHASE;
    hipLaunchKernelGGL(fwd_kernel, dim3(grid), dim3(NWAVES * 64), LDS_BYTES, stream, a);
#endif
    const hipError_t le = hipPeekAtLastError();
    if (le != hipSuccess) fprintf(stderr, "kernel_launch: launch failed: %s\n", hipGetErrorName(le));
}
```

Before: 6.162 ms.

## Restructure GEMM epilogues: batched loads, residual via accumulator init, wave id passing

Adds an init hook to each epilogue so the accumulator can be seeded, for example with the residual, instead of always zeroed. The residual path now keeps x in the bf16 buffer and writes the fp32 output only on the last layer, instead of reading and writing the fp32 output every layer. Epilogue reductions are reorganised into flat arrays so shuffles and loads are batched across rows behind scheduling barriers, and the wave id is passed in instead of being recomputed. This is meant to cut epilogue latency and global traffic, at the cost of more live registers and possible rounding differences from keeping the residual in bf16.

```diff
diff --git a/kernel.hip b/kernel.hip
--- a/kernel.hip
+++ b/kernel.hip
@@ -49,9 +49,9 @@
 __device__ __forceinline__ unsigned cvt_pk_bf16(float lo, float hi) { unsigned r; asm volatile("v_cvt_pk_bf16_f32 %0, %1, %2" : "=v"(r) : "v"(lo), "v"(hi)); return r; }
 typedef float f32x2 __attribute__((ext_vector_type(2)));
 template <class Epi, class Sched, bool ALIGN_EPI = false, bool SP2 = false>
-__device__ __forceinline__ void gemm_phase(PG8_LAS unsigned char* lds, const Gemm g, const Sched& S, const Epi& E) {
-    int tid_ = threadIdx.x; asm volatile("" : "+v"(tid_));
-    const int tid = tid_, wid = __builtin_amdgcn_readfirstlane(tid >> 6), lane = tid & 63, wr = wid >> 2, wc = wid & 3, fr = lane & 15, fq = lane >> 4;
+__device__ __forceinline__ void gemm_phase(PG8_LAS unsigned char* lds, const Gemm g, const Sched& S, const Epi& E, const int wave_id  ) {
+    int l_; asm volatile("v_mbcnt_lo_u32_b32 %0, -1, 0\n\tv_mbcnt_hi_u32_b32 %0, -1, %0" : "=v"(l_));
+    const int wid = wave_id, tid = wid * 64 + l_, lane = l_, wr = wid >> 2, wc = wid & 3, fr = lane & 15, fq = lane >> 4;
     const int K = g.K, nt = K / BK;
     unsigned voffA[2], voffB[2];
 #pragma unroll
@@ -77,14 +77,7 @@
     Unit cur, nxt; int ui = 0;
     if (!S.next(0, cur)) return;
     f32x4 acc[2][2][4][2];
-#pragma unroll
-    for (int a = 0; a < 2; ++a)
-#pragma unroll
-        for (int b = 0; b < 2; ++b)
-#pragma unroll
-            for (int m = 0; m < 4; ++m)
-#pragma unroll
-                for (int n = 0; n < 2; ++n) acc[a][b][m][n] = (f32x4){0.f, 0.f, 0.f, 0.f};
+    E.init(acc, cur, wr, wc, fr, fq);
     bf16x8 At[4][2], B0[2][2], B1[2][2];
     const char* cA = (const char*)g.A + (size_t)cur.pm * tstep + (size_t)cur.z * g.zA; const char* cB = (const char*)g.Bt + (size_t)cur.pn * tstep + (size_t)cur.z * g.zB;
     S.a_ready(cur);
@@ -142,14 +135,7 @@
         if constexpr (ALIGN_EPI) { if (wr == 0) PG8_BAR; }
         if constexpr (!Epi::AFTER_DRAIN) { E(acc, cur, wr, wc, fr, fq); S.done(cur); }
         if (!has_next) break;
-#pragma unroll
-        for (int a = 0; a < 2; ++a)
-#pragma unroll
-            for (int b = 0; b < 2; ++b)
-#pragma unroll
-                for (int m = 0; m < 4; ++m)
-#pragma unroll
-                    for (int n = 0; n < 2; ++n) acc[a][b][m][n] = (f32x4){0.f, 0.f, 0.f, 0.f};
+        E.init(acc, nxt, wr, wc, fr, fq);
         cur = nxt; cA = nA; cB = nB; ++ui;
         if constexpr (ALIGN_EPI) { if (wr == 1) PG8_BAR; }
     }
@@ -226,32 +212,58 @@
 typedef f32x4 Acc[2][2][4][2];
 using pg8::Unit;
 #define EPI_BAR() do { asm volatile("s_waitcnt lgkmcnt(0)" ::: "memory"); __builtin_amdgcn_s_barrier(); asm volatile("" ::: "memory"); } while (0)
-template <int NB> __device__ __forceinline__ void xwave_rowsum(float (&s)[2][4][NB], LAS float* P, int wr, int wc, int fr, int fq) {
-    unsigned pw = (unsigned)(uintptr_t)P + (unsigned)(((wr * 64 + fr) * NB * 4 + wc) * 4), pr = (unsigned)(uintptr_t)P + (unsigned)((wr * 64 + fr) * NB * 16);
-    asm volatile("" : "+v"(pw), "+v"(pr));
-#pragma unroll
-    for (int ai = 0; ai < 2; ++ai)
-#pragma unroll
-        for (int m = 0; m < 4; ++m)
-#pragma unroll
-            for (int b = 0; b < NB; ++b) { float v = s[ai][m][b]; v += __shfl_xor(v, 16); v += __shfl_xor(v, 32);
-                if (fq == 0) *(LAS float*)(pw + (unsigned)(((ai * 128 + m * 16) * NB + b) * 16)) = v; }
-    EPI_BAR();
-#pragma unroll
-    for (int ai = 0; ai < 2; ++ai)
-#pragma unroll
-        for (int m = 0; m < 4; ++m)
-#pragma unroll
-            for (int b = 0; b < NB; ++b) { const f32x4 t = *(const LAS f32x4*)(pr + (unsigned)(((ai * 128 + m * 16) * NB + b) * 16)); s[ai][m][b] = (t[0] + t[1]) + (t[2] + t[3]); }
-}
+#define EPI_SB() __builtin_amdgcn_sched_barrier(0)
 __device__ __forceinline__ void fresh_lane(int& fr, int& fq) { int l; asm volatile("v_mbcnt_lo_u32_b32 %0, -1, 0\n\tv_mbcnt_hi_u32_b32 %0, -1, %0" : "=v"(l)); fr = l & 15; fq = l >> 4; }
 template <class V> __device__ __forceinline__ V ldg(const void* base, unsigned boff) { return *(const V*)((const char*)base + boff); }
 template <class V> __device__ __forceinline__ void stg(void* base, unsigned boff, V v) { *(V*)((char*)base + boff) = v; }
-__device__ __forceinline__ float sum8(f32x4 a, f32x4 b) { return ((a[0] + a[1]) + (a[2] + a[3])) + ((b[0] + b[1]) + (b[2] + b[3])); }
-__device__ __forceinline__ float rstd8(const float* base, unsigned row) { return rsq(sum8(ldg<f32x4>(base, row * 32u), ldg<f32x4>(base, row * 32u + 16u)) * (1.0f / DM) + EPS); }
-#define ROWG(ai, m) ((unsigned)(row0 + (ai) * 128 + (m) * 16))
-#define EPI_AM _Pragma("unroll") for (int ai = 0; ai < 2; ++ai) _Pragma("unroll") for (int m = 0; m < 4; ++m) if ((__builtin_amdgcn_sched_barrier(0), true))
+template <int N> __device__ __forceinline__ void fq_sum(float (&v)[N]) {
+    float t[N];
+#pragma unroll
+    for (int i = 0; i < N; ++i) t[i] = __shfl_xor(v[i], 16);
+#pragma unroll
+    for (int i = 0; i < N; ++i) v[i] += t[i];
+#pragma unroll
+    for (int i = 0; i < N; ++i) t[i] = __shfl_xor(v[i], 32);
+#pragma unroll
+    for (int i = 0; i < N; ++i) v[i] += t[i];
+}
+template <int NB> __device__ __forceinline__ void xwave_rowsum(float (&s)[8 * NB], LAS float* P, int wr, int wc, int fr) {
+    unsigned pw = (unsigned)(uintptr_t)P + (unsigned)(((wr * 64 + fr) * NB * 4 + wc) * 4), pr = (unsigned)(uintptr_t)P + (unsigned)((wr * 64 + fr) * NB * 16);
+    asm volatile("" : "+v"(pw), "+v"(pr));
+    fq_sum<8 * NB>(s);
+#pragma unroll
+    for (int am = 0; am < 8; ++am)
+#pragma unroll
+        for (int b = 0; b < NB; ++b) *(LAS float*)(pw + (unsigned)((((am >> 2) * 128 + (am & 3) * 16) * NB + b) * 16)) = s[am * NB + b];
+    EPI_BAR();
+#pragma unroll
+    for (int am = 0; am < 8; ++am)
+#pragma unroll
+        for (int b = 0; b < NB; ++b) { const f32x4 t = *(const LAS f32x4*)(pr + (unsigned)((((am >> 2) * 128 + (am & 3) * 16) * NB + b) * 16)); s[am * NB + b] = (t[0] + t[1]) + (t[2] + t[3]); }
+}
+#define ROWG(am) ((unsigned)(row0 + ((am) >> 2) * 128 + ((am) & 3) * 16))
+#define EPI_AM _Pragma("unroll") for (int am = 0; am < 8; ++am)
 #define EPI_BJ _Pragma("unroll") for (int bj = 0; bj < 2; ++bj)
+#define ACC(bj, n) acc[am >> 2][bj][am & 3][n]
+__device__ __forceinline__ void rstd_rows8(const float* ssq8, int row0, int fq, float (&rs)[8]) {
+    f32x2 p[8];
+    EPI_AM p[am] = ldg<f32x2>(ssq8, ROWG(am) * 32u + fq * 8u);
+    EPI_SB();
+    EPI_AM rs[am] = p[am][0] + p[am][1];
+    fq_sum<8>(rs);
+    EPI_AM rs[am] = rsq(rs[am] * (1.0f / DM) + EPS);
+}
+#define EPI_HEAD(CV) fresh_lane(fr, fq); int row0 = u.pm * 256 + wr * 64 + fr, CV = wc * 32 + fq * (PERM ? 8 : 4); asm volatile("" : "+v"(row0), "+v"(CV), "+v"(fq))
+__device__ __forceinline__ void acc_zero(Acc& acc) {
+#pragma unroll
+    for (int a = 0; a < 2; ++a)
+#pragma unroll
+        for (int b = 0; b < 2; ++b)
+#pragma unroll
+            for (int m = 0; m < 4; ++m)
+#pragma unroll
+                for (int n = 0; n < 2; ++n) acc[a][b][m][n] = (f32x4){0.f, 0.f, 0.f, 0.f};
+}
 
 struct EpiInProj {
     static constexpr bool PERM = true, AFTER_DRAIN = false;
@@ -259,46 +271,46 @@
     bf16* hm;
     const float* gt;
     bf16* gates; LAS float* scr;
+    __device__ __forceinline__ void init(Acc& acc, const Unit&, int, int, int, int) const { acc_zero(acc); }
     __device__ __forceinline__ void operator()(Acc& acc, const Unit& u, int wr, int wc, int fr, int fq) const {
-        fresh_lane(fr, fq);
-        int row0 = u.pm * 256 + wr * 64 + fr, c8 = wc * 32 + fq * 8;
-        asm volatile("" : "+v"(row0), "+v"(c8), "+v"(fq));
+        EPI_HEAD(c8);
         const int pn = u.pn;
-        EPI_AM { const float rs = rstd8(ssqx, ROWG(ai, m));
-            EPI_BJ { acc[ai][bj][m][0] *= rs; acc[ai][bj][m][1] *= rs; } }
+        float rs[8]; rstd_rows8(ssqx, row0, fq, rs);
+        EPI_AM { EPI_BJ { ACC(bj, 0) *= rs[am]; ACC(bj, 1) *= rs[am]; } }
         if (pn >= 28) {
-            EPI_AM { const unsigned row = ROWG(ai, m);
-                EPI_BJ { f32x4 a = acc[ai][bj][m][0], b = acc[ai][bj][m][1];
+            EPI_AM { const unsigned row = ROWG(am);
+                EPI_BJ { f32x4 a = ACC(bj, 0), b = ACC(bj, 1);
 #pragma unroll
                     for (int e = 0; e < 4; ++e) { a[e] = sigmoidf_(a[e]); b[e] = sigmoidf_(b[e]); }
                     stg<u32x4>(gates, row * 12288u + ((pn - 28) * 256 + bj * 128 + c8) * 2u, pack8(a, b)); } }
             return;
         }
-        float s[2][4][2];
+        float s[16];
         const bool kr_tile = pn == 3;
-        EPI_AM { const float s0 = sumsq4(acc[ai][0][m][0]) + sumsq4(acc[ai][0][m][1]), s1 = sumsq4(acc[ai][1][m][0]) + sumsq4(acc[ai][1][m][1]);
-            s[ai][m][0] = (kr_tile && wc >= 2) ? 0.f : s0; s[ai][m][1] = kr_tile ? 0.f : s1; }
-        xwave_rowsum<2>(s, scr, wr, wc, fr, fq);
+        EPI_AM { const float s0 = sumsq4(ACC(0, 0)) + sumsq4(ACC(0, 1)), s1 = sumsq4(ACC(1, 0)) + sumsq4(ACC(1, 1));
+            s[am * 2] = (kr_tile && wc >= 2) ? 0.f : s0; s[am * 2 + 1] = kr_tile ? 0.f : s1; }
+        xwave_rowsum<2>(s, scr, wr, wc, fr);
         if (pn < 3) {
-            EPI_AM { const unsigned row = ROWG(ai, m); const float tot = s[ai][m][0] + s[ai][m][1];
-                if (wc == 0 && fq == 0) { if (pn < 2) stg<float>(ssqcq, row * 8u + pn * 4u, tot); else stg<float>(ssqckv, row * 4u, tot); }
-                EPI_BJ { const u32x4 w = pack8(acc[ai][bj][m][0], acc[ai][bj][m][1]);
+            EPI_AM { const unsigned row = ROWG(am);
+                EPI_BJ { const u32x4 w = pack8(ACC(bj, 0), ACC(bj, 1));
                     if (pn < 2) stg<u32x4>(cq, row * 1024u + (pn * 256 + bj * 128 + c8) * 2u, w); else stg<u32x4>(ckv, row * 512u + (bj * 128 + c8) * 2u, w); } }
+            if (wc == 0) { EPI_AM { const unsigned row = ROWG(am); const float tot = s[am * 2] + s[am * 2 + 1];
+                if (pn < 2) stg<float>(ssqcq, row * 8u + pn * 4u, tot); else stg<float>(ssqckv, row * 4u, tot); } }
         } else if (pn == 3) {
-            EPI_AM { const unsigned row = ROWG(ai, m);
-                if (wc == 0 && fq == 0) stg<float>(ssqkr, row * 4u, s[ai][m][0]);
-                if (wc < 2) { stg<f32x4>(kr, row * 256u + c8 * 4u, acc[ai][0][m][0]); stg<f32x4>(kr, row * 256u + c8 * 4u + 16u, acc[ai][0][m][1]); }
-                if (wc == 2 && fq == 0) { f32x4 a = acc[ai][0][m][0], b = acc[ai][0][m][1]; const f32x4 b0 = *(const f32x4*)b_f, b1 = *(const f32x4*)(b_f + 4);
+            if (wc < 2) { EPI_AM { const unsigned row = ROWG(am); stg<f32x4>(kr, row * 256u + c8 * 4u, ACC(0, 0)); stg<f32x4>(kr, row * 256u + c8 * 4u + 16u, ACC(0, 1));
+                    if (wc == 0) stg<float>(ssqkr, row * 4u, s[am * 2]); } }
+            else if (wc == 2) { const f32x4 b0 = *(const f32x4*)b_f, b1 = *(const f32x4*)(b_f + 4);
+                EPI_AM { const unsigned row = ROWG(am); f32x4 a = ACC(0, 0), b = ACC(0, 1);
 #pragma unroll
                     for (int e = 0; e < 4; ++e) { a[e] = log_sigmoidf_(a[e] + b0[e]); b[e] = log_sigmoidf_(b[e] + b1[e]); }
-                    stg<f32x4>(logf, row * 32u, a); stg<f32x4>(logf, row * 32u + 16u, b); } }
+                    if (fq == 0) { stg<f32x4>(logf, row * 32u, a); stg<f32x4>(logf, row * 32u + 16u, b); } } }
         } else {
             const int t = pn - 4, seg = t >> 2, hp = t & 3; const bool isv = seg == 2 || seg == 5;
             const f32x4 g0 = ldg<f32x4>(gt, (seg * 128 + c8) * 4u), g1 = ldg<f32x4>(gt, (seg * 128 + c8) * 4u + 16u);
             bf16* dst = hm + (size_t)seg * (8u << 20);
-            EPI_AM { const unsigned row = ROWG(ai, m), b = row >> 11, sp = row & 2047u;
-                EPI_BJ { const float rh = isv ? 1.0f : rsq(s[ai][m][bj] * (1.0f / 128.0f) + EPS); const unsigned head = hp * 2 + bj;
-                    stg<u32x4>(dst, (((b * 8u + head) * SEQ + sp) * 128u + c8) * 2u, pack8(acc[ai][bj][m][0] * rh * g0, acc[ai][bj][m][1] * rh * g1)); } }
+            EPI_AM { const unsigned row = ROWG(am), b = row >> 11, sp = row & 2047u;
+                EPI_BJ { const float rh = isv ? 1.0f : rsq(s[am * 2 + bj] * (1.0f / 128.0f) + EPS); const unsigned head = hp * 2 + bj;
+                    stg<u32x4>(dst, (((b * 8u + head) * SEQ + sp) * 128u + c8) * 2u, pack8(ACC(bj, 0) * rh * g0, ACC(bj, 1) * rh * g1)); } }
         }
     }
 };
@@ -306,92 +318,123 @@
 struct EpiQUp {
     static constexpr bool PERM = true, AFTER_DRAIN = false;
     const float* ssqcq; const float* gq; const float* cosT; const float* sinT; bf16* mq; LAS float* scr;
+    __device__ __forceinline__ void init(Acc& acc, const Unit&, int, int, int, int) const { acc_zero(acc); }
     __device__ __forceinline__ void operator()(Acc& acc, const Unit& u, int wr, int wc, int fr, int fq) const {
-        fresh_lane(fr, fq);
-        int row0 = u.pm * 256 + wr * 64 + fr, c8 = wc * 32 + fq * 8;
-        asm volatile("" : "+v"(row0), "+v"(c8), "+v"(fq));
+        EPI_HEAD(c8);
         const unsigned head = u.pn;
-        float s[2][4][1];
-        EPI_AM { const f32x2 p = ldg<f32x2>(ssqcq, ROWG(ai, m) * 8u); const float rs = rsq((p[0] + p[1]) * (1.0f / 512.0f) + EPS);
-            EPI_BJ { acc[ai][bj][m][0] *= rs; acc[ai][bj][m][1] *= rs; }
-            s[ai][m][0] = (sumsq4(acc[ai][0][m][0]) + sumsq4(acc[ai][0][m][1])) + (sumsq4(acc[ai][1][m][0]) + sumsq4(acc[ai][1][m][1])); }
-        xwave_rowsum<1>(s, scr, wr, wc, fr, fq);
-        const f32x4 g0 = ldg<f32x4>(gq, c8 * 4u), g1 = ldg<f32x4>(gq, c8 * 4u + 16u);
+        float s[8]; f32x2 p[8];
+        EPI_AM p[am] = ldg<f32x2>(ssqcq, ROWG(am) * 8u);
+        EPI_SB();
+        EPI_AM { const float rs = rsq((p[am][0] + p[am][1]) * (1.0f / 512.0f) + EPS);
+            EPI_BJ { ACC(bj, 0) *= rs; ACC(bj, 1) *= rs; }
+            s[am] = (sumsq4(ACC(0, 0)) + sumsq4(ACC(0, 1))) + (sumsq4(ACC(1, 0)) + sumsq4(ACC(1, 1))); }
+        xwave_rowsum<1>(s, scr, wr, wc, fr);
         const unsigned gi = 4 * (wc & 1) + fq;
-        const f32x4 gr1 = ldg<f32x4>(gq, (128 + 4 * gi) * 4u), gr2 = ldg<f32x4>(gq, (160 + 4 * gi) * 4u);
-        EPI_AM { const unsigned row = ROWG(ai, m), b = row >> 11, sp = row & 2047u; const float rq = rsq(s[ai][m][0] * (1.0f / 192.0f) + EPS);
-            const unsigned d = ((b * 8u + head) * SEQ + sp) * 384u;
-            stg<u32x4>(mq, d + c8 * 2u, pack8(acc[ai][0][m][0] * rq * g0, acc[ai][0][m][1] * rq * g1));
-            if (wc < 2) { const f32x4 x1 = acc[ai][1][m][0] * rq * gr1, x2 = acc[ai][1][m][1] * rq * gr2;
-                const f32x4 c = ldg<f32x4>(cosT, (sp * 32u + 4 * gi) * 4u), sn = ldg<f32x4>(sinT, (sp * 32u + 4 * gi) * 4u);
-                stg<u32x4>(mq, d + (128 + 8 * gi) * 2u, pack8(x1 * c - x2 * sn, x1 * sn + x2 * c)); } }
+        float rq[8];
+        EPI_AM rq[am] = rsq(s[am] * (1.0f / 192.0f) + EPS);
+        {
+            const f32x4 g0 = ldg<f32x4>(gq, c8 * 4u), g1 = ldg<f32x4>(gq, c8 * 4u + 16u);
+            EPI_AM { const unsigned row = ROWG(am), b = row >> 11, sp = row & 2047u;
+                stg<u32x4>(mq, ((b * 8u + head) * SEQ + sp) * 384u + c8 * 2u, pack8(ACC(0, 0) * rq[am] * g0, ACC(0, 1) * rq[am] * g1)); }
+        }
+        EPI_SB();
+        if (wc < 2) {
+            const f32x4 gr1 = ldg<f32x4>(gq, (128 + 4 * gi) * 4u), gr2 = ldg<f32x4>(gq, (160 + 4 * gi) * 4u);
+#pragma unroll
+            for (int hm2 = 0; hm2 < 4; ++hm2) {
+                f32x4 cs[2], sn[2];
+#pragma unroll
+                for (int m = 0; m < 2; ++m) { const int am = hm2 * 2 + m; const unsigned sp = ROWG(am) & 2047u; cs[m] = ldg<f32x4>(cosT, (sp * 32u + 4 * gi) * 4u); sn[m] = ldg<f32x4>(sinT, (sp * 32u + 4 * gi) * 4u); }
+                EPI_SB();
+#pragma unroll
+                for (int m = 0; m < 2; ++m) { const int am = hm2 * 2 + m; const unsigned row = ROWG(am), b = row >> 11, sp = row & 2047u;
+                    const f32x4 x1 = ACC(1, 0) * rq[am] * gr1, x2 = ACC(1, 1) * rq[am] * gr2;
+                    stg<u32x4>(mq, ((b * 8u + head) * SEQ + sp) * 384u + (128 + 8 * gi) * 2u, pack8(x1 * cs[m] - x2 * sn[m], x1 * sn[m] + x2 * cs[m])); }
+            }
+        }
     }
 };
 
 struct EpiKvUp {
     static constexpr bool PERM = true, AFTER_DRAIN = false;
     const float* ssqckv; const float* ssqkr; const float* kr; const float* gk; const float* cosT; const float* sinT; bf16* mk; bf16* mv; LAS float* scr;
+    __device__ __forceinline__ void init(Acc& acc, const Unit&, int, int, int, int) const { acc_zero(acc); }
     __device__ __forceinline__ void operator()(Acc& acc, const Unit& u, int wr, int wc, int fr, int fq) const {
-        fresh_lane(fr, fq);
-        int row0 = u.pm * 256 + wr * 64 + fr, c8 = wc * 32 + fq * 8;
-        asm volatile("" : "+v"(row0), "+v"(c8), "+v"(fq));
+        EPI_HEAD(c8);
         const unsigned head = u.pn;
-        float s[2][4][1];
-        EPI_AM { const float rs = rsq(ldg<float>(ssqckv, ROWG(ai, m) * 4u) * (1.0f / 256.0f) + EPS);
-            EPI_BJ { acc[ai][bj][m][0] *= rs; acc[ai][bj][m][1] *= rs; }
-            s[ai][m][0] = sumsq4(acc[ai][0][m][0]) + sumsq4(acc[ai][0][m][1]); }
-        xwave_rowsum<1>(s, scr, wr, wc, fr, fq);
+        float s[8], p[8], pk[8];
+        EPI_AM { p[am] = ldg<float>(ssqckv, ROWG(am) * 4u); pk[am] = ldg<float>(ssqkr, ROWG(am) * 4u); }
+        EPI_SB();
+        EPI_AM { const float rs = rsq(p[am] * (1.0f / 256.0f) + EPS);
+            EPI_BJ { ACC(bj, 0) *= rs; ACC(bj, 1) *= rs; }
+            s[am] = sumsq4(ACC(0, 0)) + sumsq4(ACC(0, 1)); }
+        xwave_rowsum<1>(s, scr, wr, wc, fr);
         const f32x4 g0 = ldg<f32x4>(gk, c8 * 4u), g1 = ldg<f32x4>(gk, c8 * 4u + 16u);
         const unsigned qi = 4 * wc + fq, i0 = 2 * qi;
         const f32x2 gr1 = ldg<f32x2>(gk, (128 + i0) * 4u), gr2 = ldg<f32x2>(gk, (160 + i0) * 4u);
         const unsigned slot = 128 + 8 * (qi >> 1) + 2 * (qi & 1);
-        EPI_AM { const unsigned row = ROWG(ai, m), b = row >> 11, sp = row & 2047u; const float rk = rsq((s[ai][m][0] + ldg<float>(ssqkr, row * 4u)) * (1.0f / 192.0f) + EPS);
-            const unsigned tok = (b * 8u + head) * SEQ + sp, dk = tok * 384u;
-            stg<u32x4>(mk, dk + c8 * 2u, pack8(acc[ai][0][m][0] * rk * g0, acc[ai][0][m][1] * rk * g1));
-            stg<u32x4>(mv, tok * 256u + c8 * 2u, pack8(acc[ai][1][m][0], acc[ai][1][m][1]));
-            const f32x2 x1 = ldg<f32x2>(kr, row * 256u + i0 * 4u) * rk * gr1, x2 = ldg<f32x2>(kr, row * 256u + (32 + i0) * 4u) * rk * gr2;
-            const f32x2 c = ldg<f32x2>(cosT, (sp * 32u + i0) * 4u), sn = ldg<f32x2>(sinT, (sp * 32u + i0) * 4u);
-            const f32x2 o1 = x1 * c - x2 * sn, o2 = x1 * sn + x2 * c;
-            stg<unsigned>(mk, dk + slot * 2u, cvt_pk_bf16(o1[0], o1[1])); stg<unsigned>(mk, dk + (slot + 4) * 2u, cvt_pk_bf16(o2[0], o2[1])); }
+#pragma unroll
+        for (int ai = 0; ai < 2; ++ai) {
+            f32x2 xa[4], xb_[4], cs[4], sn[4];
+#pragma unroll
+            for (int m = 0; m < 4; ++m) { const unsigned row = (unsigned)(row0 + ai * 128 + m * 16), sp = row & 2047u;
+                xa[m] = ldg<f32x2>(kr, row * 256u + i0 * 4u); xb_[m] = ldg<f32x2>(kr, row * 256u + (32 + i0) * 4u);
+                cs[m] = ldg<f32x2>(cosT, (sp * 32u + i0) * 4u); sn[m] = ldg<f32x2>(sinT, (sp * 32u + i0) * 4u); }
+            EPI_SB();
+#pragma unroll
+            for (int m = 0; m < 4; ++m) { const int am = ai * 4 + m; const unsigned row = ROWG(am), b = row >> 11, sp = row & 2047u; const float rk = rsq((s[am] + pk[am]) * (1.0f / 192.0f) + EPS);
+                const unsigned tok = (b * 8u + head) * SEQ + sp, dk = tok * 384u;
+                stg<u32x4>(mk, dk + c8 * 2u, pack8(ACC(0, 0) * rk * g0, ACC(0, 1) * rk * g1));
+                stg<u32x4>(mv, tok * 256u + c8 * 2u, pack8(ACC(1, 0), ACC(1, 1)));
+                const f32x2 x1 = xa[m] * rk * gr1, x2 = xb_[m] * rk * gr2;
+                const f32x2 o1 = x1 * cs[m] - x2 * sn[m], o2 = x1 * sn[m] + x2 * cs[m];
+                stg<unsigned>(mk, dk + slot * 2u, cvt_pk_bf16(o1[0], o1[1])); stg<unsigned>(mk, dk + (slot + 4) * 2u, cvt_pk_bf16(o2[0], o2[1])); }
+        }
     }
 };
 
 struct EpiBr {
     static constexpr bool PERM = true, AFTER_DRAIN = false;
     const bf16* gates; bf16* merged;
+    __device__ __forceinline__ void init(Acc& acc, const Unit&, int, int, int, int) const { acc_zero(acc); }
     __device__ __forceinline__ void operator()(Acc& acc, const Unit& u, int wr, int wc, int fr, int fq) const {
-        fresh_lane(fr, fq);
-        int row0 = u.pm * 256 + wr * 64 + fr, c8 = wc * 32 + fq * 8;
-        asm volatile("" : "+v"(row0), "+v"(c8));
+        EPI_HEAD(c8);
         const unsigned z = u.z;
-        EPI_AM { const unsigned row = ROWG(ai, m);
-            EPI_BJ { const unsigned col = u.pn * 256 + bj * 128 + c8;
-                f32x4 ga, gb; unpack8(ldg<u32x4>(gates, row * 12288u + (z * 2048u + col) * 2u), ga, gb);
-                f32x4 a = acc[ai][bj][m][0] * ga, b = acc[ai][bj][m][1] * gb;
-                const unsigned d = row * 4096u + col * 2u;
-                if (z > 0) { f32x4 pa, pb; unpack8(ldg<u32x4>(merged, d), pa, pb); a += pa; b += pb; }
-                stg<u32x4>(merged, d, pack8(a, b)); } }
+#pragma unroll
+        for (int ai = 0; ai < 2; ++ai) {
+            u32x4 gv[4][2], mv_[4][2];
+#pragma unroll
+            for (int m = 0; m < 4; ++m) { const unsigned row = (unsigned)(row0 + ai * 128 + m * 16);
+                EPI_BJ { const unsigned col = u.pn * 256 + bj * 128 + c8; gv[m][bj] = ldg<u32x4>(gates, row * 12288u + (z * 2048u + col) * 2u);
+                    mv_[m][bj] = (u32x4){0u, 0u, 0u, 0u}; if (z > 0) mv_[m][bj] = ldg<u32x4>(merged, row * 4096u + col * 2u); } }
+            EPI_SB();
+#pragma unroll
+            for (int m = 0; m < 4; ++m) { const int am = ai * 4 + m; const unsigned row = ROWG(am);
+                EPI_BJ { const unsigned col = u.pn * 256 + bj * 128 + c8;
+                    f32x4 ga, gb, pa, pb; unpack8(gv[m][bj], ga, gb); unpack8(mv_[m][bj], pa, pb);
+                    stg<u32x4>(merged, row * 4096u + col * 2u, pack8(ACC(bj, 0) * ga + pa, ACC(bj, 1) * gb + pb)); } }
+        }
     }
 };
 
-struct EpiResid {
-    static constexpr bool PERM = false, AFTER_DRAIN = false;
-    const float* xin; float* xout; bf16* xb; float* ssqx; LAS float* scr;
+template <bool FINAL> struct EpiResid {
+    static constexpr bool PERM = true, AFTER_DRAIN = false;
+    bf16* xb; float* ssqx; float* out; LAS float* scr;
+    __device__ __forceinline__ void init(Acc& acc, const Unit& u, int wr, int wc, int fr, int fq) const {
+        EPI_HEAD(c8);
+        EPI_AM { const unsigned row = ROWG(am);
+            EPI_BJ { unpack8(ldg<u32x4>(xb, (row * 2048u + u.pn * 256 + bj * 128 + c8) * 2u), ACC(bj, 0), ACC(bj, 1)); } }
+    }
     __device__ __forceinline__ void operator()(Acc& acc, const Unit& u, int wr, int wc, int fr, int fq) const {
-        fresh_lane(fr, fq);
-        int row0 = u.pm * 256 + wr * 64 + fr, c4 = wc * 32 + fq * 4;
-        asm volatile("" : "+v"(row0), "+v"(c4), "+v"(fq));
-        float s[2][4][1];
-        EPI_AM { const unsigned row = ROWG(ai, m); float q = 0.f;
-            EPI_BJ {
-#pragma unroll
-                for (int n = 0; n < 2; ++n) { const unsigned e = row * 2048u + u.pn * 256 + bj * 128 + n * 16 + c4;
-                    const f32x4 v = ldg<f32x4>(xin, e * 4u) + acc[ai][bj][m][n];
-                    stg<f32x4>(xout, e * 4u, v); q += sumsq4(v);
-                    u32x2 w; w.x = cvt_pk_bf16(v[0], v[1]); w.y = cvt_pk_bf16(v[2], v[3]); stg<u32x2>(xb, e * 2u, w); } }
-            s[ai][m][0] = q; }
-        xwave_rowsum<1>(s, scr, wr, wc, fr, fq);
-        if (wc == 0 && fq == 0) { EPI_AM { stg<float>(ssqx, ROWG(ai, m) * 32u + u.pn * 4u, s[ai][m][0]); } }
+        EPI_HEAD(c8);
+        float s[8];
+        EPI_AM { const unsigned row = ROWG(am); float q = 0.f;
+            EPI_BJ { const unsigned e = row * 2048u + u.pn * 256 + bj * 128 + c8;
+                stg<u32x4>(xb, e * 2u, pack8(ACC(bj, 0), ACC(bj, 1))); q += sumsq4(ACC(bj, 0)) + sumsq4(ACC(bj, 1));
+                if constexpr (FINAL) { stg<f32x4>(out, e * 4u, ACC(bj, 0)); stg<f32x4>(out, e * 4u + 16u, ACC(bj, 1)); } }
+            s[am] = q; }
+        xwave_rowsum<1>(s, scr, wr, wc, fr);
+        if (wc == 0) { EPI_AM { stg<float>(ssqx, ROWG(am) * 32u + u.pn * 4u, s[am]); } }
     }
 };
 
@@ -400,36 +443,34 @@
     const float* ssq8;
     const float* rstd1;
     const float* gg; bf16* dk; bf16* dv; int nk_tiles, rows_per_b, lg_rows_per_b; LAS float* scr;
+    __device__ __forceinline__ void init(Acc& acc, const Unit&, int, int, int, int) const { acc_zero(acc); }
     __device__ __forceinline__ void operator()(Acc& acc, const Unit& u, int wr, int wc, int fr, int fq) const {
-        fresh_lane(fr, fq);
-        int row0 = u.pm * 256 + wr * 64 + fr, c8 = wc * 32 + fq * 8;
-        asm volatile("" : "+v"(row0), "+v"(c8), "+v"(fq));
+        EPI_HEAD(c8);
         const int pn = u.pn;
-        EPI_AM { const unsigned row = ROWG(ai, m); const float rs = ssq8 ? rstd8(ssq8, row) : ldg<float>(rstd1, row * 4u);
-            EPI_BJ { acc[ai][bj][m][0] *= rs; acc[ai][bj][m][1] *= rs; } }
+        float rs[8];
+        if (ssq8) rstd_rows8(ssq8, row0, fq, rs); else { EPI_AM rs[am] = ldg<float>(rstd1, ROWG(am) * 4u); EPI_SB(); }
+        EPI_AM { EPI_BJ { ACC(bj, 0) *= rs[am]; ACC(bj, 1) *= rs[am]; } }
         const bool isk = pn < nk_tiles;
-        if (isk) {
-            float s[2][4][2];
-            EPI_AM { EPI_BJ { s[ai][m][bj] = sumsq4(acc[ai][bj][m][0]) + sumsq4(acc[ai][bj][m][1]); } }
-            xwave_rowsum<2>(s, scr, wr, wc, fr, fq);
-            const f32x4 g0 = ldg<f32x4>(gg, c8 * 4u), g1 = ldg<f32x4>(gg, c8 * 4u + 16u);
-            EPI_AM { EPI_BJ { const float rh = rsq(s[ai][m][bj] * (1.0f / 128.0f) + EPS); acc[ai][bj][m][0] = acc[ai][bj][m][0] * rh * g0; acc[ai][bj][m][1] = acc[ai][bj][m][1] * rh * g1; } }
-        }
+        float s[16];
+        EPI_AM { EPI_BJ { s[am * 2 + bj] = sumsq4(ACC(bj, 0)) + sumsq4(ACC(bj, 1)); } }
+        xwave_rowsum<2>(s, scr, wr, wc, fr);
+        const f32x4 g0 = isk ? ldg<f32x4>(gg, c8 * 4u) : (f32x4){1.f, 1.f, 1.f, 1.f}, g1 = isk ? ldg<f32x4>(gg, c8 * 4u + 16u) : (f32x4){1.f, 1.f, 1.f, 1.f};
         bf16* dst = isk ? dk : dv; const unsigned hp = isk ? pn : pn - nk_tiles;
-        EPI_AM { const unsigned row = ROWG(ai, m), b = row >> lg_rows_per_b, sp = row & (unsigned)(rows_per_b - 1);
-            EPI_BJ { const unsigned head = hp * 2 + bj; stg<u32x4>(dst, (((b * 4u + head) * rows_per_b + sp) * 128u + c8) * 2u, pack8(acc[ai][bj][m][0], acc[ai][bj][m][1])); } }
+        EPI_AM { const unsigned row = ROWG(am), b = row >> lg_rows_per_b, sp = row & (unsigned)(rows_per_b - 1);
+            EPI_BJ { const float rh = isk ? rsq(s[am * 2 + bj] * (1.0f / 128.0f) + EPS) : 1.0f; const unsigned head = hp * 2 + bj;
+                stg<u32x4>(dst, (((b * 4u + head) * rows_per_b + sp) * 128u + c8) * 2u, pack8(ACC(bj, 0) * rh * g0, ACC(bj, 1) * rh * g1)); } }
     }
 };
 
 struct EpiMlp1 {
     static constexpr bool PERM = true, AFTER_DRAIN = false;
     const float* ssqx; bf16* h;
+    __device__ __forceinline__ void init(Acc& acc, const Unit&, int, int, int, int) const { acc_zero(acc); }
     __device__ __forceinline__ void operator()(Acc& acc, const Unit& u, int wr, int wc, int fr, int fq) const {
-        fresh_lane(fr, fq);
-        int row0 = u.pm * 256 + wr * 64 + fr, c8 = wc * 32 + fq * 8;
-        asm volatile("" : "+v"(row0), "+v"(c8));
-        EPI_AM { const unsigned row = ROWG(ai, m); const float rs = rstd8(ssqx, row);
-            EPI_BJ { f32x4 a = acc[ai][bj][m][0] * rs, b = acc[ai][bj][m][1] * rs;
+        EPI_HEAD(c8);
+        float rs[8]; rstd_rows8(ssqx, row0, fq, rs);
+        EPI_AM { const unsigned row = ROWG(am);
+            EPI_BJ { f32x4 a = ACC(bj, 0) * rs[am], b = ACC(bj, 1) * rs[am];
 #pragma unroll
                 for (int e = 0; e < 4; ++e) { a[e] = fmaxf(a[e], 0.f); a[e] *= a[e]; b[e] = fmaxf(b[e], 0.f); b[e] *= b[e]; }
                 stg<u32x4>(h, row * 16384u + (u.pn * 256 + bj * 128 + c8) * 2u, pack8(a, b)); } }
@@ -534,10 +575,10 @@
 #define SWRITE_HV(bf) do { *(bf16x8*)(V_lds + (bf) * SHM_V + vst0) = S.st_v0; *(bf16x8*)(V_lds + (bf) * SHM_V + vst1) = S.st_v1; } while (0)
 #define SWRITE_H(bf) do { SWRITE_HV(bf); SWRITE_HK(bf); } while (0)
 template <int MODE>
-__device__ __forceinline__ void attn_block(const Blk& cur, int skv, char* lds) {
+__device__ __forceinline__ void attn_block(const Blk& cur, int skv, char* lds, const int wave_id) {
     constexpr int DK = Cfg<MODE>::DK, SHM_K = Cfg<MODE>::SHM_K, NQF = Cfg<MODE>::NQF; constexpr bool SK = Cfg<MODE>::SK;
-    int tid_ = threadIdx.x; asm volatile("" : "+v"(tid_));
-    const int tid = tid_, wid = __builtin_amdgcn_readfirstlane(tid >> 6), lane = tid & 63, r32 = lane & 31, hi = lane >> 5;
+    int l_; asm volatile("v_mbcnt_lo_u32_b32 %0, -1, 0\n\tv_mbcnt_hi_u32_b32 %0, -1, %0" : "=v"(l_));
+    const int wid = wave_id, tid = wid * 64 + l_, lane = l_, r32 = lane & 31, hi = lane >> 5;
     const int j_lo = blk_jlo<MODE>(cur.P0), j_hi = blk_jhi<MODE>(cur.P0, skv);
     const int NT = j_hi - j_lo;
     const int qlo = cur.P0 + wid * QBLK, qm = qlo + r32 - 4 * hi;
@@ -641,7 +682,7 @@
     asm volatile("s_waitcnt vmcnt(0)" ::: "memory");
     __syncthreads();
     if (threadIdx.x == 0) {
-        unsigned* bar = b.bar;
+        unsigned* bar = b.bar; asm volatile("" : "+s"(bar));
         __builtin_amdgcn_s_waitcnt(0);
         unsigned nloc = b.st[0], nx = b.st[1];
         if (nloc == 0u) { xcd_barrier_complete(bar, b.x, nloc, nx); b.st[0] = nloc; b.st[1] = nx; }
@@ -710,28 +751,42 @@
            k == IW_2 ? (size_t)8192 * 2048 : 0;
 }
 #define LIN(k, l) (args.in[k] + (size_t)(l) * in_stride(k))
+#define CAS __attribute__((address_space(4)))
+__device__ __forceinline__ Args load_args(size_t zoff) {
+    const CAS Args* p = (const CAS Args*)((const CAS char*)__builtin_amdgcn_kernarg_segment_ptr() + zoff);
+    Args a;
+#pragma unroll
+    for (int k = 0; k < N_IN; ++k) a.in[k] = (const float*)(const GAS float*)p->in[k];
+    a.out = (float*)(GAS float*)p->out; a.ws = (unsigned char*)(GAS unsigned char*)p->ws; a.g_lo = p->g_lo; a.g_hi = p->g_hi;
+    return a;
+}
+
+constexpr int I_IN = (2048 / 64) * (NIN / 64), I_UQ = (512 / 64) * (2048 / 64), I_UKV = (256 / 64) * (2048 / 64), I_BR1 = (1024 / 64) * (2048 / 64), I_OUT = (2048 / 64) * (2048 / 64),
+              I_XQ = (2048 / 64) * (512 / 64), I_XKV = (2048 / 64) * (1024 / 64), I_XO = (512 / 64) * (2048 / 64), I_1 = (2048 / 64) * (8192 / 64), I_2 = (8192 / 64) * (2048 / 64);
+constexpr int I_LAYER = I_IN + I_UQ + I_UKV + 3 * I_BR1 + I_OUT + I_XQ + I_XKV + I_XO + I_1 + I_2;
+constexpr int I_SPLIT = (I_LAYER * 9 / 20) & ~7;
+__device__ __forceinline__ void convert_item(const Args& args, unsigned char* ws, int l, int r, LAS float* scr, int lane) {
+    unsigned char* wl = ws + WS_W + (size_t)l * W_LAYER;
+    if (r < I_IN) { transpose_item<1>(LIN(IW_IN, l), 2048, DIN_SRC, LIN(IG_MIX, l), (bf16*)(wl + WO_IN), NIN / 64, scr, r, lane); return; } r -= I_IN;
+    if (r < I_UQ) { transpose_item<2>(LIN(IW_UQ, l), 512, 1536, LIN(IG_CQ, l), (bf16*)(wl + WO_UQ), 2048 / 64, scr, r, lane); return; } r -= I_UQ;
+    if (r < I_UKV) { transpose_item<0>(LIN(IW_UKV, l), 256, 2048, LIN(IG_CKV, l), (bf16*)(wl + WO_UKV), 2048 / 64, scr, r, lane); return; } r -= I_UKV;
+    if (r < 3 * I_BR1) { const int z = r / I_BR1; transpose_item<0>(LIN(IW_BR, l) + (size_t)z * 1024 * 2048, 1024, 2048, nullptr, (bf16*)(wl + WO_BR) + (size_t)z * 2048 * 1024, 2048 / 64, scr, r % I_BR1, lane); return; } r -= 3 * I_BR1;
+    if (r < I_OUT) { transpose_item<0>(LIN(IW_OUT, l), 2048, 2048, nullptr, (bf16*)(wl + WO_OUT), 2048 / 64, scr, r, lane); return; } r -= I_OUT;
+    if (r < I_XQ) { transpose_item<0>(LIN(IW_XQ, l), 2048, 512, LIN(IG_CROSS, l), (bf16*)(wl + WO_XQ), 512 / 64, scr, r, lane); return; } r -= I_XQ;
+    if (r < I_XKV) { transpose_item<0>(LIN(IW_XKV, l), 2048, 1024, LIN(IG_MEM, l), (bf16*)(wl + WO_XKV), 1024 / 64, scr, r, lane); return; } r -= I_XKV;
+    if (r < I_XO) { transpose_item<0>(LIN(IW_XO, l), 512, 2048, nullptr, (bf16*)(wl + WO_XO), 2048 / 64, scr, r, lane); return; } r -= I_XO;
+    if (r < I_1) { transpose_item<0>(LIN(IW_1, l), 2048, 8192, LIN(IG_MLP, l), (bf16*)(wl + WO_1), 8192 / 64, scr, r, lane); return; } r -= I_1;
+    transpose_item<0>(LIN(IW_2, l), 8192, 2048, nullptr, (bf16*)(wl + WO_2), 2048 / 64, scr, r, lane);
+}
+__device__ __forceinline__ void convert_range(const Args& args, unsigned char* ws, int l, int lo, int hi, int widx, int nw, LAS unsigned char* lds, int lane, int wave) {
+    LAS float* scr = (LAS float*)(lds + wave * 16640);
+    for (int it = lo + widx; it < hi; it += nw) convert_item(args, ws, l, it, scr, lane);
+}
 
 __device__ __forceinline__ void prologue(const Args& args, LAS unsigned char* lds, int lane, int wave) {
     unsigned char* ws = args.ws;
-    LAS float* scr = (LAS float*)(lds + wave * 16640);
     const int gw = blockIdx.x * NWAVES + wave, NGW = gridDim.x * NWAVES;
-    constexpr int I_IN = (2048 / 64) * (NIN / 64), I_UQ = (512 / 64) * (2048 / 64), I_UKV = (256 / 64) * (2048 / 64), I_BR1 = (1024 / 64) * (2048 / 64), I_OUT = (2048 / 64) * (2048 / 64),
-                  I_XQ = (2048 / 64) * (512 / 64), I_XKV = (2048 / 64) * (1024 / 64), I_XO = (512 / 64) * (2048 / 64), I_1 = (2048 / 64) * (8192 / 64), I_2 = (8192 / 64) * (2048 / 64);
-    constexpr int I_LAYER = I_IN + I_UQ + I_UKV + 3 * I_BR1 + I_OUT + I_XQ + I_XKV + I_XO + I_1 + I_2;
-    for (int it = gw; it < NL * I_LAYER; it += NGW) {
-        const int l = it / I_LAYER; int r = it % I_LAYER;
-        unsigned char* wl = ws + WS_W + (size_t)l * W_LAYER;
-        if (r < I_IN) { transpose_item<1>(LIN(IW_IN, l), 2048, DIN_SRC, LIN(IG_MIX, l), (bf16*)(wl + WO_IN), NIN / 64, scr, r, lane); continue; } r -= I_IN;
-        if (r < I_UQ) { transpose_item<2>(LIN(IW_UQ, l), 512, 1536, LIN(IG_CQ, l), (bf16*)(wl + WO_UQ), 2048 / 64, scr, r, lane); continue; } r -= I_UQ;
-        if (r < I_UKV) { transpose_item<0>(LIN(IW_UKV, l), 256, 2048, LIN(IG_CKV, l), (bf16*)(wl + WO_UKV), 2048 / 64, scr, r, lane); continue; } r -= I_UKV;
-        if (r < 3 * I_BR1) { const int z = r / I_BR1; transpose_item<0>(LIN(IW_BR, l) + (size_t)z * 1024 * 2048, 1024, 2048, nullptr, (bf16*)(wl + WO_BR) + (size_t)z * 2048 * 1024, 2048 / 64, scr, r % I_BR1, lane); continue; } r -= 3 * I_BR1;
-        if (r < I_OUT) { transpose_item<0>(LIN(IW_OUT, l), 2048, 2048, nullptr, (bf16*)(wl + WO_OUT), 2048 / 64, scr, r, lane); continue; } r -= I_OUT;
-        if (r < I_XQ) { transpose_item<0>(LIN(IW_XQ, l), 2048, 512, LIN(IG_CROSS, l), (bf16*)(wl + WO_XQ), 512 / 64, scr, r, lane); continue; } r -= I_XQ;
-        if (r < I_XKV) { transpose_item<0>(LIN(IW_XKV, l), 2048, 1024, LIN(IG_MEM, l), (bf16*)(wl + WO_XKV), 1024 / 64, scr, r, lane); continue; } r -= I_XKV;
-        if (r < I_XO) { transpose_item<0>(LIN(IW_XO, l), 512, 2048, nullptr, (bf16*)(wl + WO_XO), 2048 / 64, scr, r, lane); continue; } r -= I_XO;
-        if (r < I_1) { transpose_item<0>(LIN(IW_1, l), 2048, 8192, LIN(IG_MLP, l), (bf16*)(wl + WO_1), 8192 / 64, scr, r, lane); continue; } r -= I_1;
-        transpose_item<0>(LIN(IW_2, l), 8192, 2048, nullptr, (bf16*)(wl + WO_2), 2048 / 64, scr, r, lane);
-    }
+    for (int l = 0; l < NL; ++l) convert_range(args, ws, l, 0, I_LAYER, gw, NGW, lds, lane, wave);
     for (int m = gw; m < T; m += NGW) { const float s = row_to_bf16(args.in[IX] + (size_t)m * DM, (bf16*)(ws + WS_XB) + (size_t)m * DM, lane);
         if (lane < 8) ((float*)(ws + WS_SSQX))[(size_t)m * 8 + lane] = lane == 0 ? s : 0.f; }
     for (int m = gw; m < NBATCH * 256; m += NGW) { const float s = row_to_bf16(args.in[IMEM] + (size_t)m * DM, (bf16*)(ws + WS_MEMB) + (size_t)m * DM, lane);
@@ -845,8 +900,8 @@
 
     if ((PH_MASK & 1) && IN(0)) { REPS(0) { prologue(args, lds, tid0 & 63, wave); if (REP_PH == 0) __syncthreads(); } SEAM(0); }
 
-#define OPAQUE_PTRS() size_t zoff_ = 0; asm volatile("" : "+s"(zoff_)); unsigned char* ws = ws0 + zoff_;     \
-    int tid = tid0; asm volatile("" : "+v"(tid)); const int lane = tid & 63; (void)lane; unsigned char* wl = ws + WS_W + (size_t)l * W_LAYER; float* ssqx = (float*)(ws + WS_SSQX); bf16* xb = (bf16*)(ws + WS_XB); \
+#define OPAQUE_PTRS() size_t zoff_ = 0; asm volatile("" : "+s"(zoff_)); const Args args = load_args(zoff_); unsigned char* ws = args.ws;     \
+    int lane; asm volatile("v_mbcnt_lo_u32_b32 %0, -1, 0\n\tv_mbcnt_hi_u32_b32 %0, -1, %0" : "=v"(lane)); const int tid = wave * 64 + lane; (void)tid; unsigned char* wl = ws + WS_W + (size_t)l * W_LAYER; float* ssqx = (float*)(ws + WS_SSQX); bf16* xb = (bf16*)(ws + WS_XB); \
     const float* cosT = (const float*)(ws + WS_COS); const float* sinT = (const float*)(ws + WS_SIN); (void)wl; (void)ssqx; (void)xb; (void)cosT; (void)sinT
     for (int l = 0; l < NL; ++l) {
         const int gb = 1 + l * NPH;
@@ -855,7 +910,7 @@
             pg8::Gemm g{xb, (const bf16*)(wl + WO_IN), T, NIN, 2048, 0, 0}; pg8::StaticOrder S; S.init(T, NIN, G, bx);
             EpiInProj E{ssqx, (bf16*)(ws + WS_CQ), (float*)(ws + WS_SSQCQ), (bf16*)(ws + WS_CKV), (float*)(ws + WS_SSQCKV), (float*)(ws + WS_KR), (float*)(ws + WS_SSQKR),
                         (float*)(ws + WS_LOGF), LIN(IB_F, l), (bf16*)(ws + WS_FQ), (const float*)(ws + WS_GT) + l * 768, (bf16*)(ws + WS_GATES), escr};
-            pg8::gemm_phase<EpiInProj, pg8::StaticOrder, true, true>(lds, g, S, E);
+            pg8::gemm_phase<EpiInProj, pg8::StaticOrder, true, true>(lds, g, S, E, wave);
             SEAM(gb + 0);
         }
         if ((PH_MASK & 4) && IN(gb + 1)) REPS(2) {
@@ -865,10 +920,10 @@
 #endif
             if (P1MASK & 1) { pg8::Gemm g{(const bf16*)(ws + WS_CQ), (const bf16*)(wl + WO_UQ), T, 2048, 512, 0, 0}; pg8::StaticOrder S; S.init(T, 2048, G, bx);
               EpiQUp E{(const float*)(ws + WS_SSQCQ), LIN(IG_MLAQ, l), cosT, sinT, (bf16*)(ws + WS_MQ), escr};
-              pg8::gemm_phase<EpiQUp, pg8::StaticOrder, true, true>(lds, g, S, E); }
+              pg8::gemm_phase<EpiQUp, pg8::StaticOrder, true, true>(lds, g, S, E, wave); }
             if (P1MASK & 2) { pg8::Gemm g{(const bf16*)(ws + WS_CKV), (const bf16*)(wl + WO_UKV), T, 2048, 256, 0, 0}; pg8::StaticOrder S; S.init(T, 2048, G, bx);
               EpiKvUp E{(const float*)(ws + WS_SSQCKV), (const float*)(ws + WS_SSQKR), (const float*)(ws + WS_KR), LIN(IG_MLAK, l), cosT, sinT, (bf16*)(ws + WS_MK), (bf16*)(ws + WS_MV), escr + 2048};
-              pg8::gemm_phase<EpiKvUp, pg8::StaticOrder, true, true>(lds, g, S, E); }
+              pg8::gemm_phase<EpiKvUp, pg8::StaticOrder, true, true>(lds, g, S, E, wave); }
             if (P1MASK & 4) cumsum_phase((const float*)(ws + WS_LOGF), (float*)(ws + WS_CUM), lane, wave);
             SEAM(gb + 1);
         }
@@ -891,13 +946,13 @@
 #endif
                 if (A2MASK & 1) { const int qb = q; const att::Blk k{(const bf16*)(ws + WS_MQ) + ((size_t)bh * SEQ + qb * 256) * 192, (const bf16*)(ws + WS_MK) + (size_t)bh * SEQ * 192, (const bf16*)(ws + WS_MV) + (size_t)bh * SEQ * 128,
                       (bf16*)(ws + WS_Y) + ((size_t)b * SEQ + qb * 256) * 1024 + h * 128, qb * 256, 1024, nullptr, nullptr};
-                  att::attn_block<0>(k, SEQ, (char*)lds_raw); }
+                  att::attn_block<0>(k, SEQ, (char*)lds_raw, wave); }
                 if (A2MASK & 2) { const int qb = 7 - q; const att::Blk k{(const bf16*)(ws + WS_FQ) + ((size_t)bh * SEQ + qb * 256) * 128, (const bf16*)(ws + WS_FK) + (size_t)bh * SEQ * 128, (const bf16*)(ws + WS_FV) + (size_t)bh * SEQ * 128,
                       (bf16*)(ws + WS_Y) + (size_t)T * 1024 + ((size_t)b * SEQ + qb * 256) * 1024 + h * 128, qb * 256, 1024, (const float*)(ws + WS_CUM) + (size_t)bh * SEQ, nullptr};
-                  att::attn_block<1>(k, SEQ, (char*)lds_raw); }
+                  att::attn_block<1>(k, SEQ, (char*)lds_raw, wave); }
                 if (A2MASK & 4) { const int qb = q == 7 ? 0 : q == 6 ? 1 : 7 - q; const att::Blk k{(const bf16*)(ws + WS_CHQ) + ((size_t)bh * SEQ + qb * 256) * 128, (const bf16*)(ws + WS_CHK) + (size_t)bh * SEQ * 128, (const bf16*)(ws + WS_CHV) + (size_t)bh * SEQ * 128,
                       (bf16*)(ws + WS_Y) + (size_t)2 * T * 1024 + ((size_t)b * SEQ + qb * 256) * 1024 + h * 128, qb * 256, 1024, nullptr, LIN(IRELB, l) + h * 257};
-                  att::attn_block<2>(k, SEQ, (char*)lds_raw); }
+                  att::attn_block<2>(k, SEQ, (char*)lds_raw, wave); }
             }
 #endif
             __syncthreads();
@@ -907,24 +962,24 @@
             OPAQUE_PTRS();
             pg8::Gemm g{(const bf16*)(ws + WS_Y), (const bf16*)(wl + WO_BR), T, 2048, 1024, (size_t)T * 1024 * 2, (size_t)2048 * 1024 * 2}; pg8::ZOrder<3> S; S.init(T, 2048, G, bx);
             EpiBr E{(const bf16*)(ws + WS_GATES), (bf16*)(ws + WS_MERGED)};
-            pg8::gemm_phase<EpiBr, pg8::ZOrder<3>, true, true>(lds, g, S, E);
+            pg8::gemm_phase<EpiBr, pg8::ZOrder<3>, true, true>(lds, g, S, E, wave);
             SEAM(gb + 3);
         }
         if ((PH_MASK & 32) && IN(gb + 4)) REPS(5) {
             OPAQUE_PTRS();
             pg8::Gemm g{(const bf16*)(ws + WS_MERGED), (const bf16*)(wl + WO_OUT), T, 2048, 2048, 0, 0}; pg8::StaticOrder S; S.init(T, 2048, G, bx);
-            EpiResid E{l == 0 ? args.in[IX] : args.out, args.out, xb, ssqx, escr};
-            pg8::gemm_phase<EpiResid, pg8::StaticOrder, true, true>(lds, g, S, E);
+            EpiResid<false> E{xb, ssqx, nullptr, escr};
+            pg8::gemm_phase<EpiResid<false>, pg8::StaticOrder, true, true>(lds, g, S, E, wave);
             SEAM(gb + 4);
         }
         if ((PH_MASK & 64) && IN(gb + 5)) REPS(6) {
             OPAQUE_PTRS();
             { pg8::Gemm g{xb, (const bf16*)(wl + WO_XQ), T, 512, 2048, 0, 0}; pg8::StaticOrder S; S.init(T, 512, G, bx);
               EpiHeadNorm E{ssqx, nullptr, LIN(IG_XQ, l), (bf16*)(ws + WS_XQ), nullptr, 2, SEQ, 11, escr};
-              pg8::gemm_phase<EpiHeadNorm, pg8::StaticOrder, true, true>(lds, g, S, E); }
+              pg8::gemm_phase<EpiHeadNorm, pg8::StaticOrder, true, true>(lds, g, S, E, wave); }
             { pg8::Gemm g{(const bf16*)(ws + WS_MEMB), (const bf16*)(wl + WO_XKV), NBATCH * 256, 1024, 2048, 0, 0}; pg8::StaticOrder S; S.init(NBATCH * 256, 1024, G, (bx + G - 64) % G);
               EpiHeadNorm E{nullptr, (const float*)(ws + WS_RSTDMEM), LIN(IG_XK, l), (bf16*)(ws + WS_XK), (bf16*)(ws + WS_XV), 2, 256, 8, escr + 2048};
-              pg8::gemm_phase<EpiHeadNorm, pg8::StaticOrder, true, true>(lds, g, S, E); }
+              pg8::gemm_phase<EpiHeadNorm, pg8::StaticOrder, true, true>(lds, g, S, E, wave); }
             SEAM(gb + 5);
         }
         if ((PH_MASK & 128) && IN(gb + 6)) REPS(7) {
@@ -940,7 +995,7 @@
                 const int bh = c >> 3, qb = c & 7, b = bh >> 2, h = bh & 3;
                 const att::Blk k{(const bf16*)(ws + WS_XQ) + ((size_t)bh * SEQ + qb * 256) * 128, (const bf16*)(ws + WS_XK) + (size_t)bh * 256 * 128, (const bf16*)(ws + WS_XV) + (size_t)bh * 256 * 128,
                     (bf16*)(ws + WS_OX) + ((size_t)b * SEQ + qb * 256) * 512 + h * 128, qb * 256, 512, nullptr, nullptr};
-                att::attn_block<3>(k, 256, (char*)lds_raw);
+                att::attn_block<3>(k, 256, (char*)lds_raw, wave);
             }
 #endif
             __syncthreads();
@@ -949,22 +1004,22 @@
         if ((PH_MASK & 256) && IN(gb + 7)) REPS(8) {
             OPAQUE_PTRS();
             pg8::Gemm g{(const bf16*)(ws + WS_OX), (const bf16*)(wl + WO_XO), T, 2048, 512, 0, 0}; pg8::StaticOrder S; S.init(T, 2048, G, bx);
-            EpiResid E{args.out, args.out, xb, ssqx, escr};
-            pg8::gemm_phase<EpiResid, pg8::StaticOrder, true, true>(lds, g, S, E);
+            EpiResid<false> E{xb, ssqx, nullptr, escr};
+            pg8::gemm_phase<EpiResid<false>, pg8::StaticOrder, true, true>(lds, g, S, E, wave);
             SEAM(gb + 7);
         }
         if ((PH_MASK & 512) && IN(gb + 8)) REPS(9) {
             OPAQUE_PTRS();
             pg8::Gemm g{xb, (const bf16*)(wl + WO_1), T, FF, 2048, 0, 0}; pg8::StaticOrder S; S.init(T, FF, G, bx);
             EpiMlp1 E{ssqx, (bf16*)(ws + WS_H)};
-            pg8::gemm_phase<EpiMlp1, pg8::StaticOrder, true, true>(lds, g, S, E);
+            pg8::gemm_phase<EpiMlp1, pg8::StaticOrder, true, true>(lds, g, S, E, wave);
             SEAM(gb + 8);
         }
         if ((PH_MASK & 1024) && IN(gb + 9)) REPS(10) {
             OPAQUE_PTRS();
             pg8::Gemm g{(const bf16*)(ws + WS_H), (const bf16*)(wl + WO_2), T, 2048, FF, 0, 0}; pg8::StaticOrder S; S.init(T, 2048, G, bx);
-            EpiResid E{args.out, args.out, xb, ssqx, escr};
-            pg8::gemm_phase<EpiResid, pg8::StaticOrder, true, true>(lds, g, S, E);
+            if (l + 1 < NL) { EpiResid<false> E{xb, ssqx, nullptr, escr}; pg8::gemm_phase<EpiResid<false>, pg8::StaticOrder, true, true>(lds, g, S, E, wave); }
+            else { EpiResid<true> E{xb, ssqx, args.out, escr}; pg8::gemm_phase<EpiResid<true>, pg8::StaticOrder, true, true>(lds, g, S, E, wave); }
             SEAM(gb + 9);
         }
     }
```

Result: faster. 5.779 ms (-6.2%).
